# Optimization experiments

Measured on AMD Instinct MI355X. Metric: run time of the kernel, lower is better.

The kernel has to match this reference:

```python
"""One inference step of a hybrid streaming encoder trunk (DEPTH layers, Hymba-style parallel head groups).

Each layer:
  h = RMSNorm(x); p = h @ w_in (ONE combined projection, columns split among head groups)
  group A (8 q heads / 2 kv heads, head_dim 64): sliding-window GQA with per-head QK RMS-norm, rotary (theta 1e4),
          learned per-head attention sinks; chunk-causal window = own 64-frame chunk + the 2 previous whole chunks
          (WINDOW=128 rounded up to whole chunks), evaluated in banded chunk blocks.
  group B (8 heads x 64): RWKV-7 time mixing (token shift on the projected group columns, data-dependent decay,
          in-context learning rate a, vector-valued generalised delta-rule state update, per-head GroupNorm, r*k bonus,
          low-rank sigmoid gate), per-token recurrence via lax.scan.
  x = x + concat(A, B) @ w_out   (ONE output projection)
  x = x + relu(RMSNorm(x) @ w_up)^2 @ w_down

Inputs:
  x_prompt (BATCH, SEQ, D_MODEL), positions 0..SEQ-1, no history
  x_sample (DEC_BATCH, DEC_SEQ, D_MODEL), positions PAST_LEN..PAST_LEN+DEC_SEQ-1
  cache_attn_k, cache_attn_v (DEPTH, DEC_BATCH, min(WINDOW, PAST_LEN), ATT_KV_HEADS, HEAD_DIM): newest K (post norm+rope) / V rows
  state_rwkv_wkv (DEPTH, DEC_BATCH, RWKV_HEADS, RWKV_N, RWKV_N): RWKV-7 state S[value, key]
  state_rwkv_shift (DEPTH, DEC_BATCH, RWKV_COLS): last projected RWKV-group row (token-shift buffer)
  followed by weights stacked with a leading DEPTH axis.

Returns (y_prompt, y_sample,
  prompt_k (DEPTH, BATCH, min(WINDOW, SEQ), ATT_KV_HEADS, HEAD_DIM), prompt_v (same),
  prompt_wkv (DEPTH, BATCH, RWKV_HEADS, RWKV_N, RWKV_N), prompt_shift (DEPTH, BATCH, RWKV_COLS),
  sample_k (DEPTH, DEC_BATCH, DEC_SEQ, ATT_KV_HEADS, HEAD_DIM), sample_v (same),
  sample_wkv (DEPTH, DEC_BATCH, RWKV_HEADS, RWKV_N, RWKV_N), sample_shift (DEPTH, DEC_BATCH, RWKV_COLS)).
"""
import jax, jax.numpy as jnp
from jax import lax

D_MODEL = 1024
BATCH = 32
SEQ = 2048
DEPTH = 1
DEC_BATCH = 32
DEC_SEQ = 16
PAST_LEN = 4096

CHUNK = 64
WINDOW = 128
WIN_CHUNKS = WINDOW // CHUNK
HEAD_DIM = 64
ATT_HEADS = 8
ATT_KV_HEADS = 2
ATT_GROUP = ATT_HEADS // ATT_KV_HEADS
ATT_SCALE = HEAD_DIM ** -0.5
ROPE_THETA = 10000.0
RWKV_HEADS = 8
RWKV_N = 64
RWKV_W = RWKV_HEADS * RWKV_N
DECAY_LORA = 64
AAA_LORA = 64
GATE_LORA = 160
D_FF = 4 * D_MODEL
ATT_Q = ATT_HEADS * HEAD_DIM
ATT_KV = ATT_KV_HEADS * HEAD_DIM
ATT_COLS = ATT_Q + 2 * ATT_KV
RWKV_COLS = 3 * RWKV_W + DECAY_LORA + AAA_LORA + GATE_LORA
IN_COLS = ATT_COLS + RWKV_COLS
MIX_W = ATT_Q + RWKV_W
RWKV_SPLITS = (RWKV_W, 2 * RWKV_W, 3 * RWKV_W, 3 * RWKV_W + DECAY_LORA, 3 * RWKV_W + DECAY_LORA + AAA_LORA)
NORM_EPS = 1e-6
GN_EPS = 64e-5


def _rms(x, g, eps=NORM_EPS):
    xf = x.astype(jnp.float32)
    y = xf * lax.rsqrt(jnp.mean(xf * xf, axis=-1, keepdims=True) + eps)
    return (y * g.astype(jnp.float32)).astype(x.dtype)


def _rope(x, pos):
    half = HEAD_DIM // 2
    inv = ROPE_THETA ** (-jnp.arange(half, dtype=jnp.float32) / half)
    ang = pos.astype(jnp.float32)[:, None] * inv[None, :]
    cos = jnp.cos(ang)[:, None, :]
    sin = jnp.sin(ang)[:, None, :]
    xf = x.astype(jnp.float32)
    x1, x2 = xf[..., :half], xf[..., half:]
    return jnp.concatenate([x1 * cos - x2 * sin, x2 * cos + x1 * sin], axis=-1).astype(x.dtype)


def _sink_probs(s, sink):
    m = jnp.maximum(jnp.max(s, axis=-1), sink)
    p = jnp.exp(s - m[..., None])
    denom = jnp.sum(p, axis=-1) + jnp.exp(sink - m)
    return p / denom[..., None]


def _swa_prompt(q, k, v, sinks):
    B, S = q.shape[:2]
    nc = S // CHUNK
    span = (WIN_CHUNKS + 1) * CHUNK
    qb = q.reshape(B, nc, CHUNK, ATT_KV_HEADS, ATT_GROUP, HEAD_DIM)
    pad = ((0, 0), (WIN_CHUNKS * CHUNK, 0), (0, 0), (0, 0))
    kp = jnp.pad(k, pad).reshape(B, nc + WIN_CHUNKS, CHUNK, ATT_KV_HEADS, HEAD_DIM)
    vp = jnp.pad(v, pad).reshape(B, nc + WIN_CHUNKS, CHUNK, ATT_KV_HEADS, HEAD_DIM)
    kb = jnp.concatenate([kp[:, j:j + nc] for j in range(WIN_CHUNKS + 1)], axis=2)
    vb = jnp.concatenate([vp[:, j:j + nc] for j in range(WIN_CHUNKS + 1)], axis=2)
    s = jnp.einsum('bnqkgd,bnskd->bnkgqs', qb, kb, preferred_element_type=jnp.float32) * ATT_SCALE
    key_chunk = jnp.arange(nc)[:, None] + jnp.arange(span)[None, :] // CHUNK - WIN_CHUNKS
    s = jnp.where((key_chunk >= 0)[None, :, None, None, None, :], s, -jnp.inf)
    sink = sinks.reshape(ATT_KV_HEADS, ATT_GROUP)[:, :, None].astype(jnp.float32)
    pr = _sink_probs(s, sink)
    o = jnp.einsum('bnkgqs,bnskd->bnqkgd', pr.astype(vb.dtype), vb, preferred_element_type=jnp.float32)
    return o.reshape(B, S, ATT_Q).astype(q.dtype)


def _swa_sample(q, k_all, v_all, sinks):
    B, T = q.shape[:2]
    qg = q.reshape(B, T, ATT_KV_HEADS, ATT_GROUP, HEAD_DIM)
    s = jnp.einsum('btkgd,bskd->bkgts', qg, k_all, preferred_element_type=jnp.float32) * ATT_SCALE
    sink = sinks.reshape(ATT_KV_HEADS, ATT_GROUP)[:, :, None].astype(jnp.float32)
    pr = _sink_probs(s, sink)
    o = jnp.einsum('bkgts,bskd->btkgd', pr.astype(v_all.dtype), v_all, preferred_element_type=jnp.float32)
    return o.reshape(B, T, ATT_Q).astype(q.dtype)


def _wkv_scan(r, w, k, v, a, b, s0):
    def step(S, inp):
        r_t, w_t, k_t, v_t, a_t, b_t = inp
        sa = jnp.einsum('bhij,bhj->bhi', S, a_t)
        S = S * w_t[:, :, None, :] + sa[..., None] * b_t[:, :, None, :] + v_t[..., None] * k_t[:, :, None, :]
        y = jnp.einsum('bhij,bhj->bhi', S, r_t)
        return S, y
    xs = tuple(jnp.moveaxis(t, 1, 0) for t in (r, w, k, v, a, b))
    s_last, ys = lax.scan(step, s0.astype(jnp.float32), xs)
    return jnp.moveaxis(ys, 0, 1), s_last


def _rwkv(p_rw, shift_prev, wkv0, shift_mu, decay_w0, decay_w2, iclr_a0, iclr_a2, gate_g2,
          k_k, k_a, r_k, lnx_g, lnx_b):
    B, T = p_rw.shape[:2]
    f32 = jnp.float32
    prev = jnp.concatenate([shift_prev[:, None, :].astype(p_rw.dtype), p_rw[:, :-1]], axis=1)
    xs = p_rw + (prev - p_rw) * shift_mu
    r, k, v, wd, ad, gd = jnp.split(xs, RWKV_SPLITS, axis=-1)
    w = -jax.nn.softplus(-(decay_w0 + jnp.tanh(wd) @ decay_w2)) - 0.5
    a = jax.nn.sigmoid(iclr_a0 + ad @ iclr_a2)
    g = jax.nn.sigmoid(gd) @ gate_g2
    heads = lambda t: t.reshape(B, T, RWKV_HEADS, RWKV_N).astype(f32)
    kk = heads(k * k_k)
    kk = kk / jnp.maximum(jnp.sqrt(jnp.sum(kk * kk, axis=-1, keepdims=True)), 1e-12)
    k = k * (1 + (a - 1) * k_a)
    rh, kh, vh, ah = heads(r), heads(k), heads(v), heads(a)
    decay = jnp.exp(-jnp.exp(heads(w)))
    y, wkv = _wkv_scan(rh, decay, kh, vh, -kk, kk * ah, wkv0)
    mu = jnp.mean(y, axis=-1, keepdims=True)
    var = jnp.mean(jnp.square(y - mu), axis=-1, keepdims=True)
    y = ((y - mu) * lax.rsqrt(var + GN_EPS)).reshape(B, T, RWKV_W) * lnx_g.astype(f32) + lnx_b.astype(f32)
    bonus = jnp.sum(rh * kh * r_k.astype(f32), axis=-1, keepdims=True) * vh
    y = (y + bonus.reshape(B, T, RWKV_W)) * g.astype(f32)
    return y.astype(p_rw.dtype), wkv, p_rw[:, -1]


def _layer(x, pos, k_past, v_past, shift_prev, wkv0, ln1_g, w_in, q_norm_g, k_norm_g, attn_sinks,
           shift_mu, decay_w0, decay_w2, iclr_a0, iclr_a2, gate_g2, k_k, k_a, r_k, lnx_g, lnx_b,
           w_out, ln2_g, w_up, w_down):
    B, T, _ = x.shape
    h = _rms(x, ln1_g)
    p = h @ w_in
    q, k, v, p_rw = jnp.split(p, (ATT_Q, ATT_Q + ATT_KV, ATT_COLS), axis=-1)
    q = _rope(_rms(q.reshape(B, T, ATT_HEADS, HEAD_DIM), q_norm_g), pos)
    k = _rope(_rms(k.reshape(B, T, ATT_KV_HEADS, HEAD_DIM), k_norm_g), pos)
    v = v.reshape(B, T, ATT_KV_HEADS, HEAD_DIM)
    if k_past is None:
        att = _swa_prompt(q, k, v, attn_sinks)
        rows = min(WINDOW, T)
        new_k, new_v = k[:, T - rows:], v[:, T - rows:]
    else:
        k_all = jnp.concatenate([k_past.astype(k.dtype), k], axis=1)
        v_all = jnp.concatenate([v_past.astype(v.dtype), v], axis=1)
        att = _swa_sample(q, k_all, v_all, attn_sinks)
        new_k, new_v = k, v
    rw, wkv, shift_last = _rwkv(p_rw, shift_prev, wkv0, shift_mu, decay_w0, decay_w2, iclr_a0, iclr_a2,
                                gate_g2, k_k, k_a, r_k, lnx_g, lnx_b)
    x = x + jnp.concatenate([att, rw], axis=-1) @ w_out
    u = jax.nn.relu(_rms(x, ln2_g) @ w_up)
    x = x + (u * u) @ w_down
    return x, new_k, new_v, wkv, shift_last


def setup_inputs(seed: int = 0) -> dict:
    key = jax.random.key(seed)
    ks = iter(jax.random.split(key, 32))
    nrm = lambda shape, scale: jax.random.normal(next(ks), shape, jnp.float32) * scale
    L = DEPTH
    kv_rows = min(WINDOW, PAST_LEN)
    return {
        'x_prompt': nrm((BATCH, SEQ, D_MODEL), 1.0),
        'x_sample': nrm((DEC_BATCH, DEC_SEQ, D_MODEL), 1.0),
        'cache_attn_k': nrm((L, DEC_BATCH, kv_rows, ATT_KV_HEADS, HEAD_DIM), 1.0),
        'cache_attn_v': nrm((L, DEC_BATCH, kv_rows, ATT_KV_HEADS, HEAD_DIM), 1.0),
        'state_rwkv_wkv': nrm((L, DEC_BATCH, RWKV_HEADS, RWKV_N, RWKV_N), 0.3),
        'state_rwkv_shift': nrm((L, DEC_BATCH, RWKV_COLS), 1.0),
        'ln1_g': 1.0 + nrm((L, D_MODEL), 0.02),
        'w_in': nrm((L, D_MODEL, IN_COLS), D_MODEL ** -0.5),
        'q_norm_g': 1.0 + nrm((L, HEAD_DIM), 0.02),
        'k_norm_g': 1.0 + nrm((L, HEAD_DIM), 0.02),
        'attn_sinks': nrm((L, ATT_HEADS), 0.5),
        'shift_mu': jax.random.uniform(next(ks), (L, RWKV_COLS), jnp.float32),
        'decay_w0': -1.0 + nrm((L, RWKV_W), 0.5),
        'decay_w2': nrm((L, DECAY_LORA, RWKV_W), 0.5 * DECAY_LORA ** -0.5),
        'iclr_a0': nrm((L, RWKV_W), 0.3),
        'iclr_a2': nrm((L, AAA_LORA, RWKV_W), 0.5 * AAA_LORA ** -0.5),
        'gate_g2': nrm((L, GATE_LORA, RWKV_W), GATE_LORA ** -0.5),
        'k_k': 0.85 + nrm((L, RWKV_W), 0.02),
        'k_a': 1.0 + nrm((L, RWKV_W), 0.02),
        'r_k': nrm((L, RWKV_HEADS, RWKV_N), 0.1),
        'lnx_g': 1.0 + nrm((L, RWKV_W), 0.02),
        'lnx_b': nrm((L, RWKV_W), 0.02),
        'w_out': nrm((L, MIX_W, D_MODEL), MIX_W ** -0.5),
        'ln2_g': 1.0 + nrm((L, D_MODEL), 0.02),
        'w_up': nrm((L, D_MODEL, D_FF), D_MODEL ** -0.5),
        'w_down': nrm((L, D_FF, D_MODEL), D_FF ** -0.5),
    }


def reference(x_prompt, x_sample, cache_attn_k, cache_attn_v, state_rwkv_wkv, state_rwkv_shift,
              ln1_g, w_in, q_norm_g, k_norm_g, attn_sinks, shift_mu, decay_w0, decay_w2, iclr_a0, iclr_a2,
              gate_g2, k_k, k_a, r_k, lnx_g, lnx_b, w_out, ln2_g, w_up, w_down):
    Bp, Tp = x_prompt.shape[:2]
    Bs, Ts = x_sample.shape[:2]
    pos_p = jnp.arange(Tp)
    pos_s = PAST_LEN + jnp.arange(Ts)
    hp, hs = x_prompt, x_sample
    p_k, p_v, p_wkv, p_shift = [], [], [], []
    s_k, s_v, s_wkv, s_shift = [], [], [], []
    for l in range(DEPTH):
        lw = (ln1_g[l], w_in[l], q_norm_g[l], k_norm_g[l], attn_sinks[l], shift_mu[l], decay_w0[l],
              decay_w2[l], iclr_a0[l], iclr_a2[l], gate_g2[l], k_k[l], k_a[l], r_k[l], lnx_g[l], lnx_b[l],
              w_out[l], ln2_g[l], w_up[l], w_down[l])
        zero_shift = jnp.zeros((Bp, RWKV_COLS), hp.dtype)
        zero_wkv = jnp.zeros((Bp, RWKV_HEADS, RWKV_N, RWKV_N), jnp.float32)
        hp, a1, a2, a3, a4 = _layer(hp, pos_p, None, None, zero_shift, zero_wkv, *lw)
        hs, b1, b2, b3, b4 = _layer(hs, pos_s, cache_attn_k[l], cache_attn_v[l], state_rwkv_shift[l],
                                    state_rwkv_wkv[l], *lw)
        p_k.append(a1); p_v.append(a2); p_wkv.append(a3); p_shift.append(a4)
        s_k.append(b1); s_v.append(b2); s_wkv.append(b3); s_shift.append(b4)
    return (hp, hs, jnp.stack(p_k), jnp.stack(p_v), jnp.stack(p_wkv), jnp.stack(p_shift),
            jnp.stack(s_k), jnp.stack(s_v), jnp.stack(s_wkv), jnp.stack(s_shift))
```

## Files before the change

### kernel.hip

```cpp
#include <hip/hip_runtime.h>
#include <hip/hip_cooperative_groups.h>
#include <cstdio>
#include <cstdint>
namespace cg = cooperative_groups;

#ifndef MK_N_LAUNCHES
#define MK_N_LAUNCHES 1
#endif

#define GAS __attribute__((address_space(1)))
#define LAS __attribute__((address_space(3)))
typedef unsigned short bf16_t;
typedef short bf16x8 __attribute__((ext_vector_type(8)));
typedef short s16x4 __attribute__((ext_vector_type(4)));
typedef float f32x2 __attribute__((ext_vector_type(2)));
typedef float f32x4 __attribute__((ext_vector_type(4)));
typedef float f32x16 __attribute__((ext_vector_type(16)));
typedef unsigned u32x2 __attribute__((ext_vector_type(2)));
typedef unsigned u32x4 __attribute__((ext_vector_type(4)));
typedef __bf16 bf16v2 __attribute__((ext_vector_type(2)));
#define DI __device__ __forceinline__

constexpr int D_MODEL = 1024, SEQ = 2048, BATCH = 32, DEC_SEQ = 16;
constexpr int MP = BATCH * SEQ;
constexpr int MS = BATCH * DEC_SEQ;
constexpr int MT = MP + MS;
constexpr int IN_COLS = 2592, IN_PAD = 2816;
constexpr int RW_COLS = 1824, D_FF = 4096;
constexpr int NPOS = SEQ + DEC_SEQ;

constexpr size_t O_PK = 67633152, O_PV = 68157440, O_PW = 68681728, O_PS = 69730304, O_SK = 69788672, O_SV = 69854208, O_SW = 69919744, O_SS = 70968320;

constexpr size_t al256(size_t x) { return (x + 255) & ~(size_t)255; }
constexpr size_t WS_WIN = 0;
constexpr size_t WS_WOUT = WS_WIN + (size_t)IN_PAD * 1024 * 2;
constexpr size_t WS_WUP = WS_WOUT + (size_t)1024 * 1024 * 2;
constexpr size_t WS_WDN = WS_WUP + (size_t)4096 * 1024 * 2;
constexpr size_t WS_W2T = WS_WDN + (size_t)4096 * 1024 * 2;
constexpr size_t WS_A2T = WS_W2T + 512 * 64 * 2;
constexpr size_t WS_G2T = WS_A2T + 512 * 64 * 2;
constexpr size_t WS_ROPE = al256(WS_G2T + 512 * 160 * 2);
constexpr size_t WS_SSQ = al256(WS_ROPE + (size_t)NPOS * 64 * 4);
constexpr size_t WS_X1B = al256(WS_SSQ + (size_t)MT * 16 * 4);
constexpr size_t WS_H = al256(WS_X1B + (size_t)MT * 1024 * 2);
constexpr size_t WS_Q = WS_H + (size_t)MT * 1024 * 2;
constexpr size_t WS_K = WS_Q + (size_t)MT * 512 * 2;
constexpr size_t WS_V = WS_K + (size_t)MT * 128 * 2;
constexpr size_t WS_PRW = WS_V + (size_t)MT * 128 * 2;
constexpr size_t WS_MIX = WS_PRW + (size_t)MT * RW_COLS * 2;
constexpr size_t WS_AEND = WS_MIX + (size_t)MT * 1024 * 2;
constexpr size_t WS_U = WS_H;
static_assert(WS_U + (size_t)MT * 4096 * 2 <= WS_AEND, "U overlay");
constexpr size_t WS_CTL = al256(WS_AEND);
constexpr size_t CTL_BYTES = 16384;
constexpr int SPLIT_OUT = 4, SPLIT_DN = 16;
constexpr size_t WS_SLAB = WS_CTL + CTL_BYTES;
constexpr size_t WS_END = WS_SLAB + (size_t)SPLIT_DN * MS * 1024 * 4;
static_assert(WS_END <= (size_t)1 << 30, "workspace");

constexpr int LDS_BYTES = 163840;

DI unsigned pk2(float lo, float hi) { f32x2 v = {lo, hi}; return __builtin_bit_cast(unsigned, __builtin_convertvector(v, bf16v2)); }
DI float bf2f(unsigned short b) { return __builtin_bit_cast(float, (unsigned)b << 16); }
DI float bflo(unsigned w) { return __builtin_bit_cast(float, w << 16); }
DI float bfhi(unsigned w) { return __builtin_bit_cast(float, w & 0xffff0000u); }
DI u32x4 pk8(f32x4 a, f32x4 b) { u32x4 w; w.x = pk2(a[0], a[1]); w.y = pk2(a[2], a[3]); w.z = pk2(b[0], b[1]); w.w = pk2(b[2], b[3]); return w; }
DI float wave_sum(float v) {
#pragma unroll
    for (int o = 1; o < 64; o <<= 1) v += __shfl_xor(v, o);
    return v;
}
template <int CTRL> DI float dpp_f(float x) { return __builtin_bit_cast(float, __builtin_amdgcn_mov_dpp(__builtin_bit_cast(int, x), CTRL, 0xf, 0xf, true)); }
DI float quad_sum(float x) { x += dpp_f<0xB1>(x); x += dpp_f<0x4E>(x); return x; }
DI float oct_sum(float x) { x = quad_sum(x); x += dpp_f<0x141>(x); return x; }
#define LDS_WAIT() asm volatile("s_waitcnt lgkmcnt(0)" ::: "memory")
DI int lane_id() { int x; asm volatile("v_mbcnt_lo_u32_b32 %0, -1, 0\n\tv_mbcnt_hi_u32_b32 %0, -1, %0" : "=v"(x)); return x; }

namespace pg8 {
constexpr int BM = 256, BK = 64, HALF = 128, HTB = HALF * BK * 2, STAGE_BYTES = 8 * HTB, NXCD = 8, WGM = 8;
__host__ __device__ __forceinline__ int lds_byte(int r, int c) { const int st = (r >> 4) * 2 + (c >> 5), rr = r & 15, cc = c & 31, ob = rr * 64 + cc * 2; return st * 1024 + (ob ^ (((ob >> 9) & 1) << 5)); }
__host__ __device__ __forceinline__ void stage_rc(int b, int& R, int& C) { const int st = b / 1024, sb = b % 1024, swz = sb ^ (((sb >> 9) & 1) << 5); R = (st >> 1) * 16 + swz / 64; C = (st & 1) * 32 + (swz % 64) / 2; }
struct Unit { int pm, pn, k0, nk, slab; };
struct Gemm { const bf16_t* A; const bf16_t* Bt; int M, N, K; };
struct StaticOrder {
    int nM, nMm, nN, nwg, ntail, S, nkt, G, c;
    __host__ __device__ void init(int M, int N, int K, int G_, int c_, int Mmain = 0, int S_ = 1) {
        nM = M / BM; nN = N / BM; nkt = K / BK; G = G_; c = c_;
        nMm = Mmain ? Mmain / BM : nM; S = S_; nwg = nMm * nN; ntail = (nM - nMm) * nN * S;
    }
    __host__ __device__ bool next(int i, Unit& u) const {
        const long L = (long)i * G + c; if (L >= nwg + ntail) return false;
        const bool tail = L >= nwg;
        const int e = tail ? (int)(L - nwg) : 0;
        int wgid = tail ? 0 : (int)L; { const int q = nwg / NXCD, r = nwg % NXCD, xcd = wgid % NXCD, off = wgid / NXCD; wgid = (xcd < r ? xcd * (q + 1) : r * (q + 1) + (xcd - r) * q) + off; }
        const int nig = WGM * nN, gid = wgid / nig, fm = gid * WGM, gsz = (nMm - fm) < WGM ? (nMm - fm) : WGM;
        const int mpm = fm + ((wgid % nig) % gsz), mpn = (wgid % nig) / gsz;
        const int tsl = e % S, tnk = nkt / S;
        u.pm = tail ? nMm + e / (nN * S) : mpm; u.pn = tail ? (e / S) % nN : mpn;
        u.slab = tail ? tsl : -1; u.nk = tail ? tnk : nkt; u.k0 = tail ? tsl * tnk : 0;
        return true;
    }
};
template <class Epi, class Sched, bool ALIGN_EPI = true, bool SP2 = true>
__device__ __forceinline__ void gemm_phase(LAS unsigned char* lds, const Gemm g, const Sched& S, const Epi& E, int kwid) {
    const int lane = lane_id(), wid = kwid, tid = wid * 64 + lane, wr = wid >> 2, wc = wid & 3, fr = lane & 15, fq = lane >> 4;
    const int K = g.K;
    unsigned voffA[2];
#pragma unroll
    for (int i = 0; i < 2; ++i) { int R, C; stage_rc(tid * 16 + i * 8192, R, C); voffA[i] = (unsigned)(R * K + C) * 2u; }
    const size_t kstep = (size_t)(BK * 2);
    const size_t hstep = (size_t)HALF * K * 2;
    const size_t tstep = 2 * hstep;
    const unsigned ldsw = (unsigned)wid * 1024u;
    const int aoff = lds_byte(wr * 64 + fr, fq * 8), boff = lds_byte(wc * 32 + fr, fq * 8);
#define PG8_SA(b, h) (((b) * 2 + (h)) * HTB)
#define PG8_SB(b, h) ((4 + (b) * 2 + (h)) * HTB)
#define PG8_STAGE(bufoff, gbase, voff) do { _Pragma("unroll") for (int _i = 0; _i < 2; ++_i) \
        __builtin_amdgcn_global_load_lds((const unsigned*)((const char*)(gbase) + (voff)[_i]), (LAS unsigned*)(lds + (bufoff) + ldsw + _i * 8192), 16, 0, 0); } while (0)
#define PG8_LDA(dst, b, h) do { _Pragma("unroll") for (int m = 0; m < 4; ++m) _Pragma("unroll") for (int k = 0; k < 2; ++k) dst[m][k] = *(const LAS bf16x8*)(lds + PG8_SA(b, h) + aoff + m * 2048 + k * 1024); } while (0)
#define PG8_LDB(dst, b, h) do { _Pragma("unroll") for (int n = 0; n < 2; ++n) _Pragma("unroll") for (int k = 0; k < 2; ++k) dst[n][k] = *(const LAS bf16x8*)(lds + PG8_SB(b, h) + boff + n * 2048 + k * 1024); } while (0)
#define PG8_MMA(ai, bj, At, Bt) do { __builtin_amdgcn_s_setprio(1); _Pragma("unroll") for (int m = 0; m < 4; ++m) _Pragma("unroll") for (int n = 0; n < 2; ++n) _Pragma("unroll") for (int k = 0; k < 2; ++k) \
        acc[ai][bj][m][n] = __builtin_amdgcn_mfma_f32_16x16x32_bf16(Bt[n][k], At[m][k], acc[ai][bj][m][n], 0, 0, 0); __builtin_amdgcn_s_setprio(0); } while (0)
#define PG8_WAIT_V(n) asm volatile("s_waitcnt vmcnt(" #n ")" ::: "memory")
#define PG8_WAIT_L(n) asm volatile("s_waitcnt lgkmcnt(" #n ")" ::: "memory")
#define PG8_BAR __builtin_amdgcn_s_barrier()
#define PG8_SCHED __builtin_amdgcn_sched_barrier(0)
    Unit cur, nxt; int ui = 0;
    if (!S.next(0, cur)) return;
    f32x4 acc[2][2][4][2];
#pragma unroll
    for (int a = 0; a < 2; ++a)
#pragma unroll
        for (int b = 0; b < 2; ++b)
#pragma unroll
            for (int m = 0; m < 4; ++m)
#pragma unroll
                for (int n = 0; n < 2; ++n) acc[a][b][m][n] = (f32x4){0.f, 0.f, 0.f, 0.f};
    bf16x8 At[4][2], B0[2][2], B1[2][2];
    const char* cA = (const char*)g.A + (size_t)cur.pm * tstep + (size_t)cur.k0 * kstep; const char* cB = (const char*)g.Bt + (size_t)cur.pn * tstep + (size_t)cur.k0 * kstep;
    if constexpr (SP2) {
        PG8_STAGE(PG8_SB(0, 0), cB, voffA); PG8_STAGE(PG8_SB(0, 1), cB + hstep, voffA); PG8_STAGE(PG8_SA(0, 0), cA, voffA); PG8_STAGE(PG8_SA(0, 1), cA + hstep, voffA);
        if (wr == 1) PG8_BAR;
        PG8_WAIT_V(2); PG8_BAR;
        PG8_STAGE(PG8_SB(1, 0), cB + kstep, voffA); PG8_STAGE(PG8_SA(1, 0), cA + kstep, voffA); PG8_STAGE(PG8_SB(1, 1), cB + hstep + kstep, voffA);
        PG8_WAIT_V(6); PG8_BAR;
    } else {
        PG8_STAGE(PG8_SB(0, 0), cB, voffA); PG8_STAGE(PG8_SA(0, 0), cA, voffA); PG8_STAGE(PG8_SB(0, 1), cB + hstep, voffA); PG8_STAGE(PG8_SA(0, 1), cA + hstep, voffA);
        if (wr == 1) PG8_BAR;
        PG8_WAIT_V(4); PG8_BAR;
        PG8_STAGE(PG8_SB(1, 0), cB + kstep, voffA); PG8_STAGE(PG8_SA(1, 0), cA + kstep, voffA); PG8_STAGE(PG8_SB(1, 1), cB + hstep + kstep, voffA);
        PG8_WAIT_V(6); PG8_BAR;
    }
    for (;;) {
        const bool has_next = S.next(ui + 1, nxt);
        const char* nA = has_next ? (const char*)g.A + (size_t)nxt.pm * tstep + (size_t)nxt.k0 * kstep : cA; const char* nB = has_next ? (const char*)g.Bt + (size_t)nxt.pn * tstep + (size_t)nxt.k0 * kstep : cB;
        const int nt = cur.nk;
        for (int t = 0; t < nt; t += 2) {
            const bool last = (t == nt - 2);
            const char* a1 = cA + (size_t)(t + 1) * kstep;
            const char* a2 = last ? nA : cA + (size_t)(t + 2) * kstep; const char* b2 = last ? nB : cB + (size_t)(t + 2) * kstep;
            const char* a3 = a2 + kstep; const char* b3 = b2 + kstep;
            if constexpr (SP2) {
            PG8_LDB(B0, 0, 0); PG8_LDB(B1, 0, 1); PG8_SCHED; PG8_LDA(At, 0, 0); PG8_STAGE(PG8_SA(1, 1), a1 + hstep, voffA);
            PG8_WAIT_V(8); PG8_WAIT_L(0); PG8_BAR; PG8_MMA(0, 0, At, B0); PG8_MMA(0, 1, At, B1); PG8_BAR; PG8_SCHED;
            PG8_LDA(At, 0, 1); PG8_STAGE(PG8_SB(0, 0), b2, voffA); PG8_STAGE(PG8_SB(0, 1), b2 + hstep, voffA); PG8_STAGE(PG8_SA(0, 0), a2, voffA);
            PG8_WAIT_V(8); PG8_WAIT_L(0); PG8_BAR; PG8_MMA(1, 0, At, B0); PG8_MMA(1, 1, At, B1); PG8_BAR; PG8_SCHED;
            PG8_LDB(B0, 1, 0); PG8_LDB(B1, 1, 1); PG8_SCHED; PG8_LDA(At, 1, 0); PG8_STAGE(PG8_SA(0, 1), a2 + hstep, voffA);
            PG8_WAIT_V(8); PG8_WAIT_L(0); PG8_BAR; PG8_MMA(0, 0, At, B0); PG8_MMA(0, 1, At, B1); PG8_BAR; PG8_SCHED;
            PG8_LDA(At, 1, 1); PG8_STAGE(PG8_SB(1, 0), b3, voffA); PG8_STAGE(PG8_SB(1, 1), b3 + hstep, voffA); PG8_STAGE(PG8_SA(1, 0), a3, voffA);
            PG8_WAIT_V(8); PG8_WAIT_L(0); PG8_BAR; PG8_MMA(1, 0, At, B0); PG8_MMA(1, 1, At, B1); PG8_BAR; PG8_SCHED;
            } else {
            PG8_LDB(B0, 0, 0); PG8_SCHED; PG8_LDA(At, 0, 0); PG8_STAGE(PG8_SA(1, 1), a1 + hstep, voffA);
            PG8_WAIT_L(8); PG8_BAR; PG8_WAIT_L(0); PG8_MMA(0, 0, At, B0); PG8_BAR; PG8_SCHED;
            PG8_LDB(B1, 0, 1); PG8_STAGE(PG8_SB(0, 0), b2, voffA);
            PG8_BAR; PG8_WAIT_L(0); PG8_MMA(0, 1, At, B1); PG8_BAR;
            PG8_LDA(At, 0, 1); PG8_STAGE(PG8_SA(0, 0), a2, voffA);
            PG8_BAR; PG8_WAIT_L(0); PG8_MMA(1, 0, At, B0); PG8_BAR; PG8_SCHED;
            PG8_STAGE(PG8_SB(0, 1), b2 + hstep, voffA);
            PG8_WAIT_V(6); PG8_BAR; PG8_MMA(1, 1, At, B1); PG8_BAR;
            PG8_LDB(B0, 1, 0); PG8_SCHED; PG8_LDA(At, 1, 0); PG8_STAGE(PG8_SA(0, 1), a2 + hstep, voffA);
            PG8_WAIT_L(8); PG8_BAR; PG8_WAIT_L(0); PG8_MMA(0, 0, At, B0); PG8_BAR; PG8_SCHED;
            PG8_LDB(B1, 1, 1); PG8_STAGE(PG8_SB(1, 0), b3, voffA);
            PG8_BAR; PG8_WAIT_L(0); PG8_MMA(0, 1, At, B1); PG8_BAR;
            PG8_LDA(At, 1, 1); PG8_STAGE(PG8_SA(1, 0), a3, voffA);
            PG8_BAR; PG8_WAIT_L(0); PG8_MMA(1, 0, At, B0); PG8_BAR; PG8_SCHED;
            PG8_STAGE(PG8_SB(1, 1), b3 + hstep, voffA);
            PG8_WAIT_V(6); PG8_BAR; PG8_MMA(1, 1, At, B1); PG8_BAR;
            }
        }
        if constexpr (ALIGN_EPI) { if (wr == 0) PG8_BAR; }
        E(acc, cur, wr, wc, fr, fq);
        if (!has_next) break;
#pragma unroll
        for (int a = 0; a < 2; ++a)
#pragma unroll
            for (int b = 0; b < 2; ++b)
#pragma unroll
                for (int m = 0; m < 4; ++m)
#pragma unroll
                    for (int n = 0; n < 2; ++n) acc[a][b][m][n] = (f32x4){0.f, 0.f, 0.f, 0.f};
        cur = nxt; cA = nA; cB = nB; ++ui;
        if constexpr (ALIGN_EPI) { if (wr == 1) PG8_BAR; }
    }
    PG8_WAIT_V(0);
    if constexpr (!ALIGN_EPI) { if (wr == 0) PG8_BAR; }
    PG8_BAR;
#undef PG8_SA
#undef PG8_SB
#undef PG8_STAGE
#undef PG8_LDA
#undef PG8_LDB
#undef PG8_MMA
#undef PG8_WAIT_V
#undef PG8_WAIT_L
#undef PG8_BAR
#undef PG8_SCHED
}
}

enum { MAP_NAT = 0, MAP_A = 1, MAP_B = 2 };
DI int rowmap(int mode, int c) {
    if (mode == MAP_NAT) return c;
    if (mode == MAP_A) { const int rem = c & 31; return (c & ~31) + 16 * ((rem >> 2) & 1) + 4 * (rem >> 3) + (rem & 3); }
    const int rem = c & 255; return (c & ~255) + 128 * ((rem >> 5) & 1) + 32 * (rem >> 6) + 16 * ((rem >> 2) & 1) + 4 * ((rem >> 3) & 3) + (rem & 3);
}

struct EpiIn {
    GAS bf16_t* Q; GAS bf16_t* Kb; GAS bf16_t* Vb; GAS bf16_t* PRW; GAS float* out; const GAS float* rope; const GAS float* qg; const GAS float* kg;
    DI void operator()(const f32x4 (&acc)[2][2][4][2], const pg8::Unit& u, int wr, int wc, int fr, int fq) const {
        const int H = u.pn * 4 + wc;
        const int row0 = u.pm * 256 + wr * 64 + fr;
        if (H < 10) {
            const bool isq = H < 8;
            const GAS float* g = isq ? qg : kg;
            f32x4 gv[2][2];
#pragma unroll
            for (int bj = 0; bj < 2; ++bj)
#pragma unroll
                for (int n = 0; n < 2; ++n) gv[bj][n] = *(const GAS f32x4*)(g + 32 * bj + 8 * fq + 4 * n);
#pragma unroll
            for (int ai = 0; ai < 2; ++ai)
#pragma unroll
                for (int m = 0; m < 4; ++m) {
                    const int row = row0 + ai * 128 + m * 16;
                    float ss = 0.f;
#pragma unroll
                    for (int bj = 0; bj < 2; ++bj)
#pragma unroll
                        for (int n = 0; n < 2; ++n) { const f32x4 x = acc[ai][bj][m][n]; ss += (x[0] * x[0] + x[1] * x[1]) + (x[2] * x[2] + x[3] * x[3]); }
                    ss += __shfl_xor(ss, 16); ss += __shfl_xor(ss, 32);
                    float rinv = __builtin_amdgcn_rsqf(ss * (1.f / 64.f) + 1e-6f);
                    if (isq) rinv *= 0.125f;
                    const bool samp = row >= MP;
                    const int rs = row - MP;
                    const int b = samp ? (rs >> 4) : (row >> 11), t = samp ? (rs & 15) : (row & 2047);
                    const int pi = samp ? (SEQ + t) : t;
                    const GAS float* rp = rope + (size_t)pi * 64 + 8 * fq;
                    f32x4 o1[2], o2[2];
#pragma unroll
                    for (int n = 0; n < 2; ++n) {
                        const f32x4 c4 = *(const GAS f32x4*)(rp + 4 * n), s4 = *(const GAS f32x4*)(rp + 32 + 4 * n);
                        const f32x4 x1 = acc[ai][0][m][n] * rinv * gv[0][n], x2 = acc[ai][1][m][n] * rinv * gv[1][n];
                        o1[n] = x1 * c4 - x2 * s4; o2[n] = x2 * c4 + x1 * s4;
                    }
                    if (isq) {
                        GAS bf16_t* qp = Q + (size_t)row * 512 + 64 * H + 8 * fq;
                        *(GAS u32x4*)qp = pk8(o1[0], o1[1]); *(GAS u32x4*)(qp + 32) = pk8(o2[0], o2[1]);
                    } else {
                        const int kvh = H - 8;
                        GAS bf16_t* kp = Kb + (size_t)row * 128 + 64 * kvh + 8 * fq;
                        *(GAS u32x4*)kp = pk8(o1[0], o1[1]); *(GAS u32x4*)(kp + 32) = pk8(o2[0], o2[1]);
                        if (samp || t >= SEQ - 128) {
                            GAS float* op = samp ? out + O_SK + ((size_t)(b * 16 + t) * 2 + kvh) * 64 + 8 * fq : out + O_PK + ((size_t)(b * 128 + (t - (SEQ - 128))) * 2 + kvh) * 64 + 8 * fq;
                            *(GAS f32x4*)op = o1[0]; *(GAS f32x4*)(op + 4) = o1[1]; *(GAS f32x4*)(op + 32) = o2[0]; *(GAS f32x4*)(op + 36) = o2[1];
                        }
                    }
                }
        } else if (H < 12) {
            const int kvh = H - 10;
#pragma unroll
            for (int ai = 0; ai < 2; ++ai)
#pragma unroll
                for (int m = 0; m < 4; ++m) {
                    const int row = row0 + ai * 128 + m * 16;
                    const bool samp = row >= MP;
                    const int rs = row - MP;
                    const int b = samp ? (rs >> 4) : (row >> 11), t = samp ? (rs & 15) : (row & 2047);
                    GAS bf16_t* vp = Vb + (size_t)row * 128 + 64 * kvh + 8 * fq;
                    *(GAS u32x4*)vp = pk8(acc[ai][0][m][0], acc[ai][0][m][1]); *(GAS u32x4*)(vp + 32) = pk8(acc[ai][1][m][0], acc[ai][1][m][1]);
                    if (samp || t >= SEQ - 128) {
                        GAS float* op = samp ? out + O_SV + ((size_t)(b * 16 + t) * 2 + kvh) * 64 + 8 * fq : out + O_PV + ((size_t)(b * 128 + (t - (SEQ - 128))) * 2 + kvh) * 64 + 8 * fq;
                        *(GAS f32x4*)op = acc[ai][0][m][0]; *(GAS f32x4*)(op + 4) = acc[ai][0][m][1]; *(GAS f32x4*)(op + 32) = acc[ai][1][m][0]; *(GAS f32x4*)(op + 36) = acc[ai][1][m][1];
                    }
                }
        } else {
            const int cr0 = (H - 12) * 64 + 8 * fq;
#pragma unroll
            for (int ai = 0; ai < 2; ++ai)
#pragma unroll
                for (int m = 0; m < 4; ++m) {
                    const int row = row0 + ai * 128 + m * 16;
                    const bool samp = row >= MP;
                    const int rs = row - MP;
                    const int b = samp ? (rs >> 4) : (row >> 11), t = samp ? (rs & 15) : (row & 2047);
                    const bool lastrow = samp ? (t == DEC_SEQ - 1) : (t == SEQ - 1);
#pragma unroll
                    for (int bj = 0; bj < 2; ++bj) {
                        const int cr = cr0 + 32 * bj;
                        if (cr < RW_COLS) {
                            *(GAS u32x4*)(PRW + (size_t)row * RW_COLS + cr) = pk8(acc[ai][bj][m][0], acc[ai][bj][m][1]);
                            if (lastrow) { GAS float* op = out + (samp ? O_SS : O_PS) + (size_t)b * RW_COLS + cr; *(GAS f32x4*)op = acc[ai][bj][m][0]; *(GAS f32x4*)(op + 4) = acc[ai][bj][m][1]; }
                        }
                    }
                }
        }
    }
};
DI void store_slab(GAS float* slab, const f32x4 (&acc)[2][2][4][2], const pg8::Unit& u, int wr, int wc, int fr, int fq) {
    const int row0 = (u.pm * 256 - MP) + wr * 64 + fr, col0 = u.pn * 256 + wc * 32 + 4 * fq;
    GAS float* base = slab + (size_t)u.slab * MS * 1024;
#pragma unroll
    for (int ai = 0; ai < 2; ++ai)
#pragma unroll
        for (int m = 0; m < 4; ++m) {
            const size_t off = (size_t)(row0 + ai * 128 + m * 16) * 1024 + col0;
#pragma unroll
            for (int bj = 0; bj < 2; ++bj)
#pragma unroll
                for (int n = 0; n < 2; ++n) *(GAS f32x4*)(base + off + bj * 128 + n * 16) = acc[ai][bj][m][n];
        }
}
struct EpiOut {
    const GAS float* xp; const GAS float* xs; GAS float* out; GAS bf16_t* X1B; GAS float* SSQ; GAS float* slab;
    DI void operator()(const f32x4 (&acc)[2][2][4][2], const pg8::Unit& u, int wr, int wc, int fr, int fq) const {
        if (u.slab >= 0) { store_slab(slab, acc, u, wr, wc, fr, fq); return; }
        const int row0 = u.pm * 256 + wr * 64 + fr, col0 = u.pn * 256 + wc * 32 + 4 * fq;
        const GAS float* xin = (u.pm < 256) ? xp : xs - (size_t)MP * 1024;
#pragma unroll
        for (int ai = 0; ai < 2; ++ai)
#pragma unroll
            for (int m = 0; m < 4; ++m) {
                const int row = row0 + ai * 128 + m * 16; const size_t off = (size_t)row * 1024 + col0;
                float ss = 0.f;
#pragma unroll
                for (int bj = 0; bj < 2; ++bj)
#pragma unroll
                    for (int n = 0; n < 2; ++n) {
                        const f32x4 o = *(const GAS f32x4*)(xin + off + bj * 128 + n * 16) + acc[ai][bj][m][n];
                        u32x2 w; w.x = pk2(o[0], o[1]); w.y = pk2(o[2], o[3]);
                        *(GAS u32x2*)(X1B + off + bj * 128 + n * 16) = w;
                        ss += (o[0] * o[0] + o[1] * o[1]) + (o[2] * o[2] + o[3] * o[3]);
                    }
                ss += __shfl_xor(ss, 16); ss += __shfl_xor(ss, 32);
                if (fq == 0) SSQ[(size_t)row * 16 + u.pn * 4 + wc] = ss;
            }
    }
};
struct EpiUp {
    const GAS float* SSQ; GAS bf16_t* U;
    DI void operator()(const f32x4 (&acc)[2][2][4][2], const pg8::Unit& u, int wr, int wc, int fr, int fq) const {
        const int row0 = u.pm * 256 + wr * 64 + fr, col0 = u.pn * 256 + wc * 32 + 8 * fq;
#pragma unroll
        for (int ai = 0; ai < 2; ++ai)
#pragma unroll
            for (int m = 0; m < 4; ++m) {
                const int row = row0 + ai * 128 + m * 16;
                const GAS f32x4* sp = (const GAS f32x4*)(SSQ + (size_t)row * 16);
                const f32x4 a = sp[0], b = sp[1], c = sp[2], d = sp[3];
                const f32x4 t4 = (a + b) + (c + d);
                const float tot = (t4[0] + t4[1]) + (t4[2] + t4[3]);
                const float s2 = 1.0f / (tot * (1.f / 1024.f) + 1e-6f);
#pragma unroll
                for (int bj = 0; bj < 2; ++bj) {
                    f32x4 v0 = acc[ai][bj][m][0], v1 = acc[ai][bj][m][1];
#pragma unroll
                    for (int j = 0; j < 4; ++j) { const float r0 = fmaxf(v0[j], 0.f), r1 = fmaxf(v1[j], 0.f); v0[j] = r0 * r0 * s2; v1[j] = r1 * r1 * s2; }
                    *(GAS u32x4*)(U + (size_t)row * D_FF + col0 + bj * 128) = pk8(v0, v1);
                }
            }
    }
};
struct EpiDown {
    GAS float* out; GAS float* slab; const GAS bf16_t* X1B;
    DI void operator()(const f32x4 (&acc)[2][2][4][2], const pg8::Unit& u, int wr, int wc, int fr, int fq) const {
        if (u.slab >= 0) { store_slab(slab, acc, u, wr, wc, fr, fq); return; }
        const int row0 = u.pm * 256 + wr * 64 + fr, col0 = u.pn * 256 + wc * 32 + 4 * fq;
#pragma unroll
        for (int ai = 0; ai < 2; ++ai)
#pragma unroll
            for (int m = 0; m < 4; ++m) {
                const size_t off = (size_t)(row0 + ai * 128 + m * 16) * 1024 + col0;
#pragma unroll
                for (int bj = 0; bj < 2; ++bj)
#pragma unroll
                    for (int n = 0; n < 2; ++n) { const u32x2 w = *(const GAS u32x2*)(X1B + off + bj * 128 + n * 16);
                        *(GAS f32x4*)(out + off + bj * 128 + n * 16) = (f32x4){bflo(w.x), bfhi(w.x), bflo(w.y), bfhi(w.y)} + acc[ai][bj][m][n]; }
            }
    }
};

DI void p0_transpose_item(const GAS float* W, int K, int N, GAS bf16_t* WT, int mode, const GAS float* kscale, LAS float* scr, int item, int lane) {
    const int nblk = N / 32, kb = item / nblk, nb = item % nblk, k0 = 64 * kb, n0 = 32 * nb;
#pragma unroll 8
    for (int i = 0; i < 32; ++i) { const int kk = 2 * i + (lane >> 5); float v = W[(size_t)(k0 + kk) * N + n0 + (lane & 31)]; if (kscale) v *= kscale[k0 + kk]; scr[kk * 33 + (lane & 31)] = v; }
    LDS_WAIT();
    const int c = lane & 7;
#pragma unroll
    for (int j = 0; j < 4; ++j) { const int n = (lane >> 3) + 8 * j; const LAS float* s = scr + (8 * c) * 33 + n;
        u32x4 o; o.x = pk2(s[0 * 33], s[1 * 33]); o.y = pk2(s[2 * 33], s[3 * 33]); o.z = pk2(s[4 * 33], s[5 * 33]); o.w = pk2(s[6 * 33], s[7 * 33]);
        *(GAS u32x4*)(WT + (size_t)rowmap(mode, n0 + n) * K + k0 + 8 * c) = o; }
    LDS_WAIT();
}
DI void sincos_d(double x, double& s, double& c) {
    const double TWO_PI = 6.283185307179586476925287;
    const double n = __builtin_rint(x * (1.0 / TWO_PI));
    const double r = x - n * TWO_PI, r2 = r * r;
    double ps = 1.0, pc = 1.0;
#pragma unroll
    for (int k = 14; k >= 1; --k) { ps = 1.0 - ps * r2 / (double)((2 * k) * (2 * k + 1)); pc = 1.0 - pc * r2 / (double)((2 * k - 1) * (2 * k)); }
    s = r * ps; c = pc;
}

struct Params { const float* in[26]; float* out; unsigned char* ws; int ph_lo, ph_hi; };

DI void phase0(const Params& p, LAS unsigned char* lds, int G, int kwid) {
    const int lane = lane_id(), wave = kwid, tid = wave * 64 + lane;
    const int gw = blockIdx.x * 8 + wave, NGW = G * 8;
    LAS float* scr = (LAS float*)(lds + wave * 8704);
    unsigned char* ws = p.ws;
    const GAS float* w_in = (const GAS float*)p.in[7]; const GAS float* w_out = (const GAS float*)p.in[22]; const GAS float* w_up = (const GAS float*)p.in[24]; const GAS float* w_dn = (const GAS float*)p.in[25];
    const GAS float* ln2 = (const GAS float*)p.in[23];
    constexpr int I_IN = 16 * (IN_COLS / 32), I_OUT = 16 * 32, I_UP = 16 * 128, I_DN = 64 * 32, NITEMS = I_IN + I_OUT + I_UP + I_DN;
    for (int it = gw; it < NITEMS; it += NGW) {
        int r = it;
        if (r < I_IN) { p0_transpose_item(w_in, 1024, IN_COLS, (GAS bf16_t*)(ws + WS_WIN), MAP_B, nullptr, scr, r, lane); continue; } r -= I_IN;
        if (r < I_OUT) { p0_transpose_item(w_out, 1024, 1024, (GAS bf16_t*)(ws + WS_WOUT), MAP_NAT, nullptr, scr, r, lane); continue; } r -= I_OUT;
        if (r < I_UP) { p0_transpose_item(w_up, 1024, 4096, (GAS bf16_t*)(ws + WS_WUP), MAP_A, ln2, scr, r, lane); continue; } r -= I_UP;
        p0_transpose_item(w_dn, 4096, 1024, (GAS bf16_t*)(ws + WS_WDN), MAP_NAT, nullptr, scr, r, lane);
    }
    const int gt = blockIdx.x * 512 + tid, NGT = G * 512;
    for (int i = gt; i < (IN_PAD - IN_COLS) * 128; i += NGT) { const int c = IN_COLS + i / 128; *(GAS u32x4*)((GAS bf16_t*)(ws + WS_WIN) + (size_t)rowmap(MAP_B, c) * 1024 + (i % 128) * 8) = (u32x4){0u, 0u, 0u, 0u}; }
    { const GAS float* w2 = (const GAS float*)p.in[13]; const GAS float* a2 = (const GAS float*)p.in[15]; const GAS float* g2 = (const GAS float*)p.in[16];
      GAS bf16_t* W2T = (GAS bf16_t*)(ws + WS_W2T); GAS bf16_t* A2T = (GAS bf16_t*)(ws + WS_A2T); GAS bf16_t* G2T = (GAS bf16_t*)(ws + WS_G2T);
      for (int i = gt; i < 512 * 32; i += NGT) { const int n = i >> 5, k2 = (i & 31) * 2;
          *(GAS unsigned*)(W2T + n * 64 + k2) = pk2(w2[k2 * 512 + n], w2[(k2 + 1) * 512 + n]);
          *(GAS unsigned*)(A2T + n * 64 + k2) = pk2(a2[k2 * 512 + n], a2[(k2 + 1) * 512 + n]); }
      for (int i = gt; i < 512 * 80; i += NGT) { const int n = i / 80, k2 = (i % 80) * 2; *(GAS unsigned*)(G2T + n * 160 + k2) = pk2(g2[k2 * 512 + n], g2[(k2 + 1) * 512 + n]); } }
    { GAS float* rope = (GAS float*)(ws + WS_ROPE);
      for (int i = gt; i < NPOS * 32; i += NGT) { const int pi = i >> 5, f = i & 31; const int pos = pi < SEQ ? pi : 4096 + (pi - SEQ);
          const float inv = (float)exp(-(double)f * (9.210340371976182736 / 32.0));
          const float ang = (float)pos * inv;
          double s, c; sincos_d((double)ang, s, c);
          rope[(size_t)pi * 64 + f] = (float)c; rope[(size_t)pi * 64 + 32 + f] = (float)s; } }
    { const GAS float* g1 = (const GAS float*)p.in[6]; GAS bf16_t* Hh = (GAS bf16_t*)(ws + WS_H);
      f32x4 gv[4];
#pragma unroll
      for (int j = 0; j < 4; ++j) gv[j] = *((const GAS f32x4*)g1 + lane + 64 * j);
      for (int m = gw; m < MT; m += NGW) {
          const GAS float* xrow = (m < MP) ? (const GAS float*)p.in[0] + (size_t)m * 1024 : (const GAS float*)p.in[1] + (size_t)(m - MP) * 1024;
          const GAS f32x4* xr = (const GAS f32x4*)xrow + lane;
          f32x4 v[4]; float s = 0.f;
#pragma unroll
          for (int j = 0; j < 4; ++j) { v[j] = xr[64 * j]; s += (v[j][0] * v[j][0] + v[j][1] * v[j][1]) + (v[j][2] * v[j][2] + v[j][3] * v[j][3]); }
          const float rinv = __builtin_amdgcn_rsqf(wave_sum(s) * (1.f / 1024.f) + 1e-6f);
          GAS u32x2* o8 = (GAS u32x2*)(Hh + (size_t)m * 1024) + lane;
#pragma unroll
          for (int j = 0; j < 4; ++j) { const f32x4 y = v[j] * rinv * gv[j]; u32x2 w; w.x = pk2(y[0], y[1]); w.y = pk2(y[2], y[3]); o8[64 * j] = w; }
      } }
}

constexpr int KS_STRIDE = 144;
constexpr int VT_STRIDE = 392;
constexpr int VT_OFF = 192 * KS_STRIDE;
#define MFMA32(a, b, c) __builtin_amdgcn_mfma_f32_32x32x16_bf16((a), (b), (c), 0, 0, 0)

DI void attn_store_kv(LAS unsigned char* lds, int row, int ch, u32x4 kv, u32x4 vv) {
    *(LAS u32x4*)(lds + row * KS_STRIDE + ch * 16) = kv;
    LAS unsigned short* vt = (LAS unsigned short*)(lds + VT_OFF + (8 * ch) * VT_STRIDE + row * 2);
    const unsigned w[4] = {vv.x, vv.y, vv.z, vv.w};
#pragma unroll
    for (int i = 0; i < 4; ++i) { vt[(2 * i) * (VT_STRIDE / 2)] = (unsigned short)(w[i] & 0xffffu); vt[(2 * i + 1) * (VT_STRIDE / 2)] = (unsigned short)(w[i] >> 16); }
}
DI void attn_wave(LAS unsigned char* lds, const GAS bf16_t* qptr  , GAS bf16_t* optr, float sink, int kt0, int nkt, bool mask_last_half, bool do_store, int lane) {
    const int r = lane & 31, h = lane >> 5;
    bf16x8 qf[4];
#pragma unroll
    for (int ks = 0; ks < 4; ++ks) qf[ks] = *(const GAS bf16x8*)(qptr + 16 * ks + 8 * h);
    f32x16 st[6];
#pragma unroll
    for (int kt = 0; kt < 6; ++kt) {
#pragma unroll
        for (int i = 0; i < 16; ++i) st[kt][i] = 0.f;
        if (kt >= kt0 && kt < nkt) {
#pragma unroll
            for (int ks = 0; ks < 4; ++ks) { const bf16x8 kf = *(const LAS bf16x8*)(lds + (32 * kt + r) * KS_STRIDE + (16 * ks + 8 * h) * 2); st[kt] = MFMA32(kf, qf[ks], st[kt]); }
        }
    }
    float mx = sink;
#pragma unroll
    for (int kt = 0; kt < 6; ++kt) if (kt >= kt0 && kt < nkt) {
#pragma unroll
        for (int i = 0; i < 16; ++i) { const bool dead = mask_last_half && kt == nkt - 1 && i >= 8; if (!dead) mx = fmaxf(mx, st[kt][i]); }
    }
    mx = fmaxf(mx, __shfl_xor(mx, 32));
    float l = 0.f;
#pragma unroll
    for (int kt = 0; kt < 6; ++kt) if (kt >= kt0 && kt < nkt) {
#pragma unroll
        for (int i = 0; i < 16; ++i) { const bool dead = mask_last_half && kt == nkt - 1 && i >= 8; const float pv = dead ? 0.f : __expf(st[kt][i] - mx); st[kt][i] = pv; l += pv; }
    }
    l += __shfl_xor(l, 32);
    const float inv = 1.0f / (l + __expf(sink - mx));
    f32x16 ot[2];
#pragma unroll
    for (int dt = 0; dt < 2; ++dt)
#pragma unroll
        for (int i = 0; i < 16; ++i) ot[dt][i] = 0.f;
#pragma unroll
    for (int kt = 0; kt < 6; ++kt) if (kt >= kt0 && kt < nkt) {
#pragma unroll
        for (int s = 0; s < 2; ++s) {
            u32x4 pw; pw.x = pk2(st[kt][8 * s], st[kt][8 * s + 1]); pw.y = pk2(st[kt][8 * s + 2], st[kt][8 * s + 3]); pw.z = pk2(st[kt][8 * s + 4], st[kt][8 * s + 5]); pw.w = pk2(st[kt][8 * s + 6], st[kt][8 * s + 7]);
            const bf16x8 pf = __builtin_bit_cast(bf16x8, pw);
#pragma unroll
            for (int dt = 0; dt < 2; ++dt) {
                const LAS unsigned char* vp = lds + VT_OFF + (32 * dt + r) * VT_STRIDE + (32 * kt + 16 * s + 4 * h) * 2;
                const u32x2 v0 = *(const LAS u32x2*)vp, v1 = *(const LAS u32x2*)(vp + 16);
                u32x4 vw; vw.x = v0.x; vw.y = v0.y; vw.z = v1.x; vw.w = v1.y;
                ot[dt] = MFMA32(__builtin_bit_cast(bf16x8, vw), pf, ot[dt]);
            }
        }
    }
    if (do_store) {
#pragma unroll
        for (int dt = 0; dt < 2; ++dt)
#pragma unroll
            for (int rg = 0; rg < 4; ++rg) {
                u32x2 w; w.x = pk2(ot[dt][4 * rg] * inv, ot[dt][4 * rg + 1] * inv); w.y = pk2(ot[dt][4 * rg + 2] * inv, ot[dt][4 * rg + 3] * inv);
                *(GAS u32x2*)(optr + 32 * dt + 8 * rg + 4 * h) = w;
            }
    }
}
DI void attn_phase(const Params& p, LAS unsigned char* lds, int G, int kwid) {
    const int lane = lane_id(), wid = kwid, tid = wid * 64 + lane;
    unsigned char* ws = p.ws;
    const GAS bf16_t* Q = (const GAS bf16_t*)(ws + WS_Q); const GAS bf16_t* Kb = (const GAS bf16_t*)(ws + WS_K); const GAS bf16_t* Vb = (const GAS bf16_t*)(ws + WS_V);
    GAS bf16_t* MIX = (GAS bf16_t*)(ws + WS_MIX);
    const GAS float* sinks = (const GAS float*)p.in[10];
    constexpr int NPI = BATCH * 32 * 2, NSI = BATCH * 2;
    for (int it = blockIdx.x; it < NPI + NSI; it += G) {
        __syncthreads();
        if (it < NPI) {
            const int g = it & 1, n = (it >> 1) & 31, b = it >> 6;
            const int kt0 = n >= 2 ? 0 : (2 - n) * 2;
            const int krow0 = b * SEQ + 64 * (n - 2);
#pragma unroll
            for (int i = 0; i < 3; ++i) {
                const int cid = tid + 512 * i, row = cid >> 3, ch = cid & 7;
                if (row >= 32 * kt0) {
                    const size_t go = (size_t)(krow0 + row) * 128 + 64 * g + 8 * ch;
                    attn_store_kv(lds, row, ch, *(const GAS u32x4*)(Kb + go), *(const GAS u32x4*)(Vb + go));
                }
            }
            __syncthreads();
            const int hq = 4 * g + (wid >> 1);
            const int qrow = b * SEQ + 64 * n + 32 * (wid & 1) + (lane & 31);
            attn_wave(lds, Q + (size_t)qrow * 512 + 64 * hq, MIX + (size_t)qrow * 1024 + 64 * hq, sinks[hq], kt0, 6, false, true, lane);
        } else {
            const int si = it - NPI, g = si & 1, b = si >> 1;
            const GAS float* ck = (const GAS float*)p.in[2]; const GAS float* cv = (const GAS float*)p.in[3];
#pragma unroll
            for (int i = 0; i < 3; ++i) {
                const int cid = tid + 512 * i, row = cid >> 3, ch = cid & 7;
                if (row < 160) {
                    u32x4 kv = {0u, 0u, 0u, 0u}, vv = {0u, 0u, 0u, 0u};
                    if (row < 128) {
                        const size_t go = ((size_t)(b * 128 + row) * 2 + g) * 64 + 8 * ch;
                        kv = pk8(*(const GAS f32x4*)(ck + go), *(const GAS f32x4*)(ck + go + 4)); vv = pk8(*(const GAS f32x4*)(cv + go), *(const GAS f32x4*)(cv + go + 4));
                    } else if (row < 144) {
                        const size_t go = (size_t)(MP + b * 16 + (row - 128)) * 128 + 64 * g + 8 * ch;
                        kv = *(const GAS u32x4*)(Kb + go); vv = *(const GAS u32x4*)(Vb + go);
                    }
                    attn_store_kv(lds, row, ch, kv, vv);
                }
            }
            __syncthreads();
            if (wid < 4) {
                const int hq = 4 * g + wid;
                const int qrow = MP + b * 16 + (lane & 15);
                attn_wave(lds, Q + (size_t)qrow * 512 + 64 * hq, MIX + (size_t)qrow * 1024 + 64 * hq, sinks[hq], 0, 5, true, (lane & 31) < 16, lane);
            }
        }
    }
    __syncthreads();
}

constexpr int NHELP = 6;
constexpr int SL_AQ = 0, AQ_STR = 136;
constexpr int SL_GH = SL_AQ + 32 * AQ_STR, GH_STR = 48;
constexpr int SL_VT = SL_GH + 32 * GH_STR, T_STR = 48;
constexpr int SL_KT = SL_VT + 64 * T_STR;
constexpr int SL_BT = SL_KT + 64 * T_STR, BT_STR = 40;
constexpr int SL_WV = SL_BT + 64 * BT_STR;
constexpr int SL_PB = SL_WV + 256;
constexpr int SL_BON = SL_PB + 16 * 128 * 2;
constexpr int SLOT_BYTES = SL_BON + 64;
constexpr int RW_SLOTS = 0;
constexpr int RW_LW2 = RW_SLOTS + NHELP * SLOT_BYTES;
constexpr int RW_LA2 = RW_LW2 + 64 * 144;
constexpr int RW_LG2 = RW_LA2 + 64 * 144;
constexpr int RW_CV = RW_LG2 + 64 * 336;
constexpr int RW_MUL = RW_CV + 10 * 64 * 4;
constexpr int RW_FLG = RW_MUL + 288 * 4;
constexpr int RW_END = RW_FLG + 3 * 8 * 4;
static_assert(RW_END <= LDS_BYTES - 16, "rwkv LDS");
enum { CV_W0 = 0, CV_A0, CV_KK, CV_KA, CV_RK, CV_LG, CV_LB, CV_MR, CV_MK, CV_MV };
#define MFMA16(a, b, c) __builtin_amdgcn_mfma_f32_16x16x32_bf16((a), (b), (c), 0, 0, 0)

struct RwSeq { const GAS bf16_t* prw; const GAS bf16_t* act; const GAS float* shift0; const GAS float* wkv0; GAS float* wkv_out; GAS bf16_t* mix; int ntok; int h; };

DI void unpk8(u32x4 w, float (&o)[8]) { o[0] = bflo(w.x); o[1] = bfhi(w.x); o[2] = bflo(w.y); o[3] = bfhi(w.y); o[4] = bflo(w.z); o[5] = bfhi(w.z); o[6] = bflo(w.w); o[7] = bfhi(w.w); }
DI unsigned dpp_shr1_u(unsigned x) { return (unsigned)__builtin_amdgcn_update_dpp(0, (int)x, 0x111, 0xf, 0xf, true); }
template <int CTRL> DI float dpp_shr_f(float x) { return __builtin_bit_cast(float, __builtin_amdgcn_update_dpp(0, __builtin_bit_cast(int, x), CTRL, 0xf, 0xf, true)); }
DI void flag_wait(volatile LAS unsigned* f, unsigned v) { unsigned sp = 0; while (*f < v) { __builtin_amdgcn_s_sleep(1); if (++sp > (1u << 24)) break; } asm volatile("" ::: "memory"); }
DI void flag_set(volatile LAS unsigned* f, unsigned v, int ln) { asm volatile("s_waitcnt vmcnt(0) lgkmcnt(0)" ::: "memory"); if (ln == 0) *f = v; }
DI bf16x8 pack8f(const float (&x)[8]) { u32x4 w; w.x = pk2(x[0], x[1]); w.y = pk2(x[2], x[3]); w.z = pk2(x[4], x[5]); w.w = pk2(x[6], x[7]); return __builtin_bit_cast(bf16x8, w); }

DI void lora_act_pass(const Params& p, int G, int kwid) {
    const GAS bf16_t* PRW = (const GAS bf16_t*)(p.ws + WS_PRW); GAS bf16_t* ACTB = (GAS bf16_t*)(p.ws + WS_X1B);
    const GAS float* mu = (const GAS float*)p.in[11] + 1536; const GAS float* sh = (const GAS float*)p.in[5];
    for (int i = blockIdx.x * 512 + kwid * 64 + lane_id(); i < MT * 36; i += G * 512) {
        const int row = i / 36, pc = i - row * 36, d = pc * 8;
        const bool samp = row >= MP; const int t = samp ? ((row - MP) & 15) : (row & 2047);
        float c[8], pv[8], xs[8];
        unpk8(*(const GAS u32x4*)(PRW + (size_t)row * RW_COLS + 1536 + d), c);
        if (t > 0) unpk8(*(const GAS u32x4*)(PRW + (size_t)(row - 1) * RW_COLS + 1536 + d), pv);
        else if (samp) { const GAS float* sp = sh + (size_t)((row - MP) >> 4) * RW_COLS + 1536 + d; const f32x4 a = *(const GAS f32x4*)sp, b = *(const GAS f32x4*)(sp + 4);
#pragma unroll
            for (int j = 0; j < 4; ++j) { pv[j] = a[j]; pv[4 + j] = b[j]; } }
        else {
#pragma unroll
            for (int j = 0; j < 8; ++j) pv[j] = 0.f; }
        const f32x4 m0 = *(const GAS f32x4*)(mu + d), m1 = *(const GAS f32x4*)(mu + d + 4);
#pragma unroll
        for (int j = 0; j < 8; ++j) {
            const float x = c[j] + (pv[j] - c[j]) * (j < 4 ? m0[j] : m1[j - 4]);
            xs[j] = d < 64 ? 1.0f - 2.0f * __builtin_amdgcn_rcpf(__expf(2.0f * x) + 1.0f) : (d < 128 ? x : __builtin_amdgcn_rcpf(1.0f + __expf(-x)));
        }
        u32x4 w; w.x = pk2(xs[0], xs[1]); w.y = pk2(xs[2], xs[3]); w.z = pk2(xs[4], xs[5]); w.w = pk2(xs[6], xs[7]);
        *(GAS u32x4*)(ACTB + (size_t)row * 288 + d) = w;
    }
}
DI void rw_helper_chunk(LAS unsigned char* lds, const RwSeq& sq, int m, unsigned k, int hw, int ln_) {
    int ln = ln_; asm volatile("" : "+v"(ln));
    const int tk = ln & 15, q = ln >> 4, t = 16 * m + tk;
    LAS unsigned char* sl = lds + RW_SLOTS + hw * SLOT_BYTES;
    const LAS float* CV = (const LAS float*)(lds + RW_CV);
    volatile LAS unsigned* FLG = (volatile LAS unsigned*)(lds + RW_FLG);
    const GAS bf16_t* prow = sq.prw + (size_t)t * RW_COLS;
    const bool tk0 = tk == 0;
    const GAS bf16_t* pprev = prow - RW_COLS;
    const bool gprev = tk0 && t > 0, sprev = tk0 && t == 0 && sq.shift0 != nullptr;
    f32x4 aw[4], aa[4], ag[4];
    f32x4 rr[4], kx[4];
    u32x2 vvp[4];
    float ssq = 0.f;
    {
        bf16x8 f[9]; u32x2 rraw[3][4], rbnd[3][4];
        const GAS bf16_t* arow = sq.act + (size_t)t * 288 + 8 * q;
#pragma unroll
        for (int ks = 0; ks < 9; ++ks) f[ks] = *(const GAS bf16x8*)(arow + 32 * ks);
#pragma unroll
        for (int w = 0; w < 3; ++w)
#pragma unroll
            for (int ct = 0; ct < 4; ++ct) {
                const int col = w * 512 + 64 * sq.h + 16 * ct + 4 * q;
                rraw[w][ct] = *(const GAS u32x2*)(prow + col); rbnd[w][ct] = (u32x2){0u, 0u};
                if (gprev) rbnd[w][ct] = *(const GAS u32x2*)(pprev + col);
                else if (sprev) { const f32x4 x = *(const GAS f32x4*)(sq.shift0 + col); u32x2 o; o.x = pk2(x[0], x[1]); o.y = pk2(x[2], x[3]); rbnd[w][ct] = o; }
            }
#pragma unroll
        for (int ct = 0; ct < 4; ++ct) {
            const int wrow = 16 * ct + tk;
            f32x4 x = {0.f, 0.f, 0.f, 0.f}, y = x, z = x;
#pragma unroll
            for (int ks = 0; ks < 2; ++ks) {
                x = MFMA16(*(const LAS bf16x8*)(lds + RW_LW2 + wrow * 144 + (32 * ks + 8 * q) * 2), f[ks], x);
                y = MFMA16(*(const LAS bf16x8*)(lds + RW_LA2 + wrow * 144 + (32 * ks + 8 * q) * 2), f[2 + ks], y);
            }
#pragma unroll
            for (int ks = 0; ks < 5; ++ks) z = MFMA16(*(const LAS bf16x8*)(lds + RW_LG2 + wrow * 336 + (32 * ks + 8 * q) * 2), f[4 + ks], z);
            aw[ct] = x; aa[ct] = y; ag[ct] = z;
        }
#pragma unroll
        for (int ct = 0; ct < 4; ++ct) {
            const int c = 16 * ct + 4 * q;
#pragma unroll
            for (int w = 0; w < 3; ++w) {
                u32x2 pw; pw.x = dpp_shr1_u(rraw[w][ct].x); pw.y = dpp_shr1_u(rraw[w][ct].y);
                if (tk0) pw = rbnd[w][ct];
                const f32x4 cu = (f32x4){bflo(rraw[w][ct].x), bfhi(rraw[w][ct].x), bflo(rraw[w][ct].y), bfhi(rraw[w][ct].y)};
                const f32x4 pr = (f32x4){bflo(pw.x), bfhi(pw.x), bflo(pw.y), bfhi(pw.y)};
                const f32x4 mu = *(const LAS f32x4*)(CV + (CV_MR + w) * 64 + c);
                const f32x4 xs = cu + (pr - cu) * mu;
                if (w == 0) rr[ct] = xs; else if (w == 1) kx[ct] = xs; else { u32x2 o; o.x = pk2(xs[0], xs[1]); o.y = pk2(xs[2], xs[3]); vvp[ct] = o; }
            }
            const f32x4 kkr = kx[ct] * *(const LAS f32x4*)(CV + CV_KK * 64 + c);
            ssq += (kkr[0] * kkr[0] + kkr[1] * kkr[1]) + (kkr[2] * kkr[2] + kkr[3] * kkr[3]);
        }
    }
    ssq += __shfl_xor(ssq, 16); ssq += __shfl_xor(ssq, 32);
    const float kinv = __builtin_amdgcn_rsqf(fmaxf(ssq, 1e-24f));
    flag_wait(FLG + 16 + hw, k);
    u32x2 fa2[4], fb2[4], fk2[4], fr2[4];
    u32x2 Bbp[4], Kbp[4];
    float bon = 0.f;
#pragma unroll
    for (int ct = 0; ct < 4; ++ct) {
        const int c = 16 * ct + 4 * q;
        const f32x4 w0 = *(const LAS f32x4*)(CV + CV_W0 * 64 + c), a0 = *(const LAS f32x4*)(CV + CV_A0 * 64 + c), kkc = *(const LAS f32x4*)(CV + CV_KK * 64 + c),
                    kac = *(const LAS f32x4*)(CV + CV_KA * 64 + c), rkc = *(const LAS f32x4*)(CV + CV_RK * 64 + c);
        f32x4 Bb, Kb, Wc, xa, xb, xk, xr;
#pragma unroll
        for (int j = 0; j < 4; ++j) {
            const float lw = -0.60653066f * __builtin_amdgcn_rcpf(1.0f + __expf(-(w0[j] + aw[ct][j])));
            float cl = lw;
            cl += dpp_shr_f<0x111>(cl); cl += dpp_shr_f<0x112>(cl); cl += dpp_shr_f<0x114>(cl); cl += dpp_shr_f<0x118>(cl);
            const float E = __expf(cl), Einv = __builtin_amdgcn_rcpf(E);
            const float Ep = dpp_shr_f<0x111>(E), Em1 = tk0 ? 1.0f : Ep;
            const float WC = __shfl(E, (ln & 48) | 15);
            const float sg = __builtin_amdgcn_rcpf(1.0f + __expf(-(a0[j] + aa[ct][j])));
            const float kp = kx[ct][j] * (1.0f + (sg - 1.0f) * kac[j]);
            const float ah = kx[ct][j] * kkc[j] * kinv;
            const float bt = ah * sg * Einv, kt = kp * Einv;
            xa[j] = -ah * Em1; xb[j] = bt; xk[j] = kt; xr[j] = rr[ct][j] * E;
            Bb[j] = bt * WC; Kb[j] = kt * WC; Wc[j] = WC;
            bon += rr[ct][j] * kp * rkc[j];
        }
        { u32x2 o; o.x = pk2(xa[0], xa[1]); o.y = pk2(xa[2], xa[3]); fa2[ct] = o; o.x = pk2(xb[0], xb[1]); o.y = pk2(xb[2], xb[3]); fb2[ct] = o;
          o.x = pk2(xk[0], xk[1]); o.y = pk2(xk[2], xk[3]); fk2[ct] = o; o.x = pk2(xr[0], xr[1]); o.y = pk2(xr[2], xr[3]); fr2[ct] = o;
          o.x = pk2(Bb[0], Bb[1]); o.y = pk2(Bb[2], Bb[3]); Bbp[ct] = o; o.x = pk2(Kb[0], Kb[1]); o.y = pk2(Kb[2], Kb[3]); Kbp[ct] = o; }
        if (tk0) *(LAS f32x4*)(sl + SL_WV + c * 4) = Wc;
        { u32x2 gw; gw.x = pk2(ag[ct][0], ag[ct][1]); gw.y = pk2(ag[ct][2], ag[ct][3]);
          *(LAS u32x2*)(sl + SL_PB + tk * 256 + c * 2) = gw; *(LAS u32x2*)(sl + SL_PB + tk * 256 + 128 + c * 2) = vvp[ct]; }
        { const unsigned aw2[2] = {fa2[ct].x, fa2[ct].y}, rw2[2] = {fr2[ct].x, fr2[ct].y};
#pragma unroll
          for (int j = 0; j < 4; ++j) { const int sh = (j & 1) * 16;
              *(LAS unsigned short*)(sl + SL_VT + (c + j) * T_STR + tk * 2) = (unsigned short)(aw2[j >> 1] >> sh);
              *(LAS unsigned short*)(sl + SL_KT + (c + j) * T_STR + tk * 2) = (unsigned short)(rw2[j >> 1] >> sh); } }
    }
    bon += __shfl_xor(bon, 16); bon += __shfl_xor(bon, 32);
    if (q == 0) *(LAS float*)(sl + SL_BON + tk * 4) = bon;
    f32x4 Mab, Mak, Mbr, Mkr;
    { u32x4 w_;
#define RW_FR(P, KS) (w_.x = P[2 * (KS)].x, w_.y = P[2 * (KS)].y, w_.z = P[2 * (KS) + 1].x, w_.w = P[2 * (KS) + 1].y, __builtin_bit_cast(bf16x8, w_))
      const bf16x8 fa0 = RW_FR(fa2, 0), fa1 = RW_FR(fa2, 1), fb0 = RW_FR(fb2, 0), fb1 = RW_FR(fb2, 1), fk0 = RW_FR(fk2, 0), fk1 = RW_FR(fk2, 1), fr0 = RW_FR(fr2, 0), fr1 = RW_FR(fr2, 1);
#undef RW_FR
      const f32x4 z = {0.f, 0.f, 0.f, 0.f};
      Mab = MFMA16(fb1, fa1, MFMA16(fb0, fa0, z)); Mak = MFMA16(fk1, fa1, MFMA16(fk0, fa0, z));
      Mbr = MFMA16(fb1, fr1, MFMA16(fb0, fr0, z)); Mkr = MFMA16(fk1, fr1, MFMA16(fk0, fr0, z)); }
#pragma unroll
    for (int j = 0; j < 4; ++j) { const int s_ = 4 * q + j; if (s_ >= tk) { Mab[j] = 0.f; Mak[j] = 0.f; } if (s_ > tk) { Mbr[j] = 0.f; Mkr[j] = 0.f; } }
    LAS float* MabL = (LAS float*)(sl + SL_AQ); LAS float* MakL = MabL + 256; LAS float* MbrL = MabL + 512; LAS float* TNL = MabL + 768;
#pragma unroll
    for (int j = 0; j < 4; ++j) { const int o_ = (4 * q + j) * 16 + tk; MabL[o_] = Mab[j]; MakL[o_] = Mak[j]; MbrL[o_] = Mbr[j]; }
    LDS_WAIT();
    float Y[16];
    {
        f32x4 mm[8][2];
#pragma unroll
        for (int i = 0; i < 8; ++i) { mm[i][0] = *(const LAS f32x4*)(MabL + (8 + i) * 16 + 8); mm[i][1] = *(const LAS f32x4*)(MabL + (8 + i) * 16 + 12); }
#pragma unroll
        for (int s_ = 15; s_ >= 8; --s_) { float acc = (s_ == tk) ? 1.0f : 0.0f;
#pragma unroll
            for (int u = s_ + 1; u < 16; ++u) acc += Y[u] * mm[s_ - 8][(u - 8) >> 2][(u - 8) & 3];
            Y[s_] = acc; }
    }
    {
        f32x4 mm[4][3];
#pragma unroll
        for (int i = 0; i < 4; ++i)
#pragma unroll
            for (int g4 = 0; g4 < 3; ++g4) mm[i][g4] = *(const LAS f32x4*)(MabL + (4 + i) * 16 + 4 + 4 * g4);
#pragma unroll
        for (int s_ = 7; s_ >= 4; --s_) { float acc = (s_ == tk) ? 1.0f : 0.0f;
#pragma unroll
            for (int u = s_ + 1; u < 16; ++u) acc += Y[u] * mm[s_ - 4][(u - 4) >> 2][(u - 4) & 3];
            Y[s_] = acc; }
    }
    {
        f32x4 mm[4][4];
#pragma unroll
        for (int i = 0; i < 4; ++i)
#pragma unroll
            for (int g4 = 0; g4 < 4; ++g4) mm[i][g4] = *(const LAS f32x4*)(MabL + i * 16 + 4 * g4);
#pragma unroll
        for (int s_ = 3; s_ >= 0; --s_) { float acc = (s_ == tk) ? 1.0f : 0.0f;
#pragma unroll
            for (int u = s_ + 1; u < 16; ++u) acc += Y[u] * mm[s_][u >> 2][u & 3];
            Y[s_] = acc; }
    }
    if (q == 0) {
#pragma unroll
        for (int s_ = 0; s_ < 16; ++s_) TNL[s_ * 16 + tk] = Y[s_];
    }
    LDS_WAIT();
    float mbc[16];
#pragma unroll
    for (int u = 0; u < 16; ++u) mbc[u] = MbrL[u * 16 + tk];
    f32x4 Nq;
#pragma unroll
    for (int j = 0; j < 4; ++j) {
        const LAS float* row = TNL + (4 * q + j) * 16; float acc = 0.f;
#pragma unroll
        for (int g4 = 0; g4 < 4; ++g4) { const f32x4 x = *(const LAS f32x4*)(row + 4 * g4); acc += (x[0] * mbc[4 * g4] + x[1] * mbc[4 * g4 + 1]) + (x[2] * mbc[4 * g4 + 2] + x[3] * mbc[4 * g4 + 3]); }
        Nq[j] = acc;
    }
    LDS_WAIT();
#pragma unroll
    for (int j = 0; j < 4; ++j) TNL[(4 * q + j) * 16 + tk] = Nq[j];
    LDS_WAIT();
    float Nc[16];
#pragma unroll
    for (int u = 0; u < 16; ++u) Nc[u] = TNL[u * 16 + tk];
    f32x4 Gq, Hq;
#pragma unroll
    for (int j = 0; j < 4; ++j) {
        const LAS float* row = MakL + (4 * q + j) * 16; float ag_ = 0.f, ah_ = 0.f;
#pragma unroll
        for (int g4 = 0; g4 < 4; ++g4) { const f32x4 x = *(const LAS f32x4*)(row + 4 * g4);
            ag_ += (x[0] * Y[4 * g4] + x[1] * Y[4 * g4 + 1]) + (x[2] * Y[4 * g4 + 2] + x[3] * Y[4 * g4 + 3]);
            ah_ += (x[0] * Nc[4 * g4] + x[1] * Nc[4 * g4 + 1]) + (x[2] * Nc[4 * g4 + 2] + x[3] * Nc[4 * g4 + 3]); }
        Gq[j] = ag_; Hq[j] = ah_ + Mkr[j];
    }
    bf16x8 bA, bQ;
    { float xa[8], xq[8];
#pragma unroll
      for (int e = 0; e < 8; ++e) {
          xa[e] = (q == 2) ? Y[e] : ((q == 3) ? Y[8 + e] : 0.f);
          xq[e] = (q == 2) ? Nc[e] : ((q == 3) ? Nc[8 + e] : (((q << 3) + e == tk) ? 1.0f : 0.f));
      }
      bA = pack8f(xa); bQ = pack8f(xq); }
    f32x4 dA[4], dQ[4];
#pragma unroll
    for (int ct = 0; ct < 4; ++ct) {
        const int crow = 16 * ct + tk;
        const bf16x8 af = *(const LAS bf16x8*)(sl + ((q < 2) ? SL_KT : SL_VT) + crow * T_STR + (q & 1) * 16);
        const f32x4 z = {0.f, 0.f, 0.f, 0.f};
        dA[ct] = MFMA16(af, bA, z); dQ[ct] = MFMA16(af, bQ, z);
    }
    LDS_WAIT();
#pragma unroll
    for (int ct = 0; ct < 4; ++ct) {
        u32x2 o; o.x = pk2(dA[ct][0], dA[ct][1]); o.y = pk2(dA[ct][2], dA[ct][3]); *(LAS u32x2*)(sl + SL_AQ + tk * AQ_STR + (16 * ct + 4 * q) * 2) = o;
        o.x = pk2(dQ[ct][0], dQ[ct][1]); o.y = pk2(dQ[ct][2], dQ[ct][3]); *(LAS u32x2*)(sl + SL_AQ + (16 + tk) * AQ_STR + (16 * ct + 4 * q) * 2) = o;
    }
    { u32x2 o; o.x = pk2(Gq[0], Gq[1]); o.y = pk2(Gq[2], Gq[3]); *(LAS u32x2*)(sl + SL_GH + tk * GH_STR + (4 * q) * 2) = o;
      o.x = pk2(Hq[0], Hq[1]); o.y = pk2(Hq[2], Hq[3]); *(LAS u32x2*)(sl + SL_GH + (16 + tk) * GH_STR + (4 * q) * 2) = o; }
#pragma unroll
    for (int ct = 0; ct < 4; ++ct) {
        const unsigned bw[2] = {Bbp[ct].x, Bbp[ct].y}, kw[2] = {Kbp[ct].x, Kbp[ct].y};
        const unsigned vw[2] = {vvp[ct].x, vvp[ct].y};
#pragma unroll
        for (int j = 0; j < 4; ++j) {
            const int c = 16 * ct + 4 * q + j; const int sh = (j & 1) * 16;
            *(LAS unsigned short*)(sl + SL_BT + c * BT_STR + tk * 2) = (unsigned short)(bw[j >> 1] >> sh);
            *(LAS unsigned short*)(sl + SL_KT + c * T_STR + tk * 2) = (unsigned short)(kw[j >> 1] >> sh);
            *(LAS unsigned short*)(sl + SL_VT + c * T_STR + tk * 2) = (unsigned short)(vw[j >> 1] >> sh);
        }
    }
    flag_set(FLG + hw, k + 1, ln);
}
DI void rw_post_chunk(LAS unsigned char* lds, const RwSeq& sq, int m, int hw, int lane_) {
    int lane = lane_; asm volatile("" : "+v"(lane));
    LAS unsigned char* sl = lds + RW_SLOTS + hw * SLOT_BYTES;
    const int tk = lane >> 2, cq = lane & 3, c0 = 16 * cq, t = 16 * m + tk;
    const LAS float* yb = (const LAS float*)(sl + SL_AQ) + tk * 64 + c0;
    const LAS float* CV = (const LAS float*)(lds + RW_CV);
    f32x4 y[4]; float s = 0.f;
#pragma unroll
    for (int i = 0; i < 4; ++i) { y[i] = *(const LAS f32x4*)(yb + 4 * i); s += (y[i][0] + y[i][1]) + (y[i][2] + y[i][3]); }
    const float mu = quad_sum(s) * (1.f / 64.f);
    float qv = 0.f;
#pragma unroll
    for (int i = 0; i < 4; ++i) { y[i] = y[i] - mu; qv += (y[i][0] * y[i][0] + y[i][1] * y[i][1]) + (y[i][2] * y[i][2] + y[i][3] * y[i][3]); }
    const float rs = __builtin_amdgcn_rsqf(quad_sum(qv) * (1.f / 64.f) + 64e-5f);
    const float bon = *(const LAS float*)(sl + SL_BON + tk * 4);
    const LAS bf16_t* pbp = (const LAS bf16_t*)(sl + SL_PB) + tk * 128 + c0;
    float g[16], v[16];
    { float t8[8]; unpk8(*(const LAS u32x4*)pbp, t8);
#pragma unroll
      for (int j = 0; j < 8; ++j) g[j] = t8[j];
      unpk8(*(const LAS u32x4*)(pbp + 8), t8);
#pragma unroll
      for (int j = 0; j < 8; ++j) g[8 + j] = t8[j];
      unpk8(*(const LAS u32x4*)(pbp + 64), t8);
#pragma unroll
      for (int j = 0; j < 8; ++j) v[j] = t8[j];
      unpk8(*(const LAS u32x4*)(pbp + 72), t8);
#pragma unroll
      for (int j = 0; j < 8; ++j) v[8 + j] = t8[j]; }
    f32x4 o[4];
#pragma unroll
    for (int i = 0; i < 4; ++i) {
        const f32x4 lg = *(const LAS f32x4*)(CV + CV_LG * 64 + c0 + 4 * i), lb = *(const LAS f32x4*)(CV + CV_LB * 64 + c0 + 4 * i);
#pragma unroll
        for (int j = 0; j < 4; ++j) o[i][j] = ((y[i][j] * rs) * lg[j] + lb[j] + v[4 * i + j] * bon) * g[4 * i + j];
    }
    GAS bf16_t* op = sq.mix + (size_t)t * 1024 + 512 + 64 * sq.h + c0;
    *(GAS u32x4*)op = pk8(o[0], o[1]); *(GAS u32x4*)(op + 8) = pk8(o[2], o[3]);
}
DI bf16x8 pack_acc8(const f32x16& x, int s2) {
    u32x4 w;
    if (s2 == 0) { w.x = pk2(x[0], x[1]); w.y = pk2(x[2], x[3]); w.z = pk2(x[4], x[5]); w.w = pk2(x[6], x[7]); }
    else { w.x = pk2(x[8], x[9]); w.y = pk2(x[10], x[11]); w.z = pk2(x[12], x[13]); w.w = pk2(x[14], x[15]); }
    return __builtin_bit_cast(bf16x8, w);
}
DI void rwkv_phase(const Params& p, LAS unsigned char* lds, int G, int kwid) {
    const int wid = kwid;
    unsigned char* ws = p.ws;
    volatile LAS unsigned* FLG = (volatile LAS unsigned*)(lds + RW_FLG);
    for (int it = blockIdx.x; it < 2 * BATCH * 8; it += G) {
        const bool samp = it >= BATCH * 8;
        const int bh = samp ? it - BATCH * 8 : it, b = bh >> 3, h = bh & 7;
        RwSeq sq;
        const int row0 = samp ? MP + b * DEC_SEQ : b * SEQ;
        sq.prw = (const GAS bf16_t*)(ws + WS_PRW) + (size_t)row0 * RW_COLS;
        sq.mix = (GAS bf16_t*)(ws + WS_MIX) + (size_t)row0 * 1024;
        sq.act = (const GAS bf16_t*)(ws + WS_X1B) + (size_t)row0 * 288;
        sq.shift0 = samp ? (const GAS float*)p.in[5] + (size_t)b * RW_COLS : nullptr;
        sq.wkv0 = samp ? (const GAS float*)p.in[4] + (size_t)bh * 4096 : nullptr;
        sq.wkv_out = (GAS float*)p.out + (samp ? O_SW : O_PW) + (size_t)bh * 4096;
        sq.ntok = samp ? DEC_SEQ : SEQ; sq.h = h;
        const int NC = sq.ntok / 16;
        __syncthreads();
        int td = wid * 64 + lane_id(); asm volatile("" : "+v"(td));
        { const GAS bf16_t* W2T = (const GAS bf16_t*)(ws + WS_W2T) + (size_t)(64 * h) * 64; const GAS bf16_t* A2T = (const GAS bf16_t*)(ws + WS_A2T) + (size_t)(64 * h) * 64;
          const GAS bf16_t* G2T = (const GAS bf16_t*)(ws + WS_G2T) + (size_t)(64 * h) * 160;
          { const int row = td >> 3, ch = td & 7;
            *(LAS u32x4*)(lds + RW_LW2 + row * 144 + ch * 16) = *(const GAS u32x4*)(W2T + row * 64 + ch * 8);
            *(LAS u32x4*)(lds + RW_LA2 + row * 144 + ch * 16) = *(const GAS u32x4*)(A2T + row * 64 + ch * 8); }
          for (int i = td; i < 64 * 20; i += 512) { const int row = i / 20, ch = i % 20; *(LAS u32x4*)(lds + RW_LG2 + row * 336 + ch * 16) = *(const GAS u32x4*)(G2T + row * 160 + ch * 8); }
          LAS float* CV = (LAS float*)(lds + RW_CV);
          if (td < 64) {
              const int c = 64 * h + td;
              CV[CV_W0 * 64 + td] = ((const GAS float*)p.in[12])[c]; CV[CV_A0 * 64 + td] = ((const GAS float*)p.in[14])[c];
              CV[CV_KK * 64 + td] = ((const GAS float*)p.in[17])[c]; CV[CV_KA * 64 + td] = ((const GAS float*)p.in[18])[c];
              CV[CV_RK * 64 + td] = ((const GAS float*)p.in[19])[c]; CV[CV_LG * 64 + td] = ((const GAS float*)p.in[20])[c];
              CV[CV_LB * 64 + td] = ((const GAS float*)p.in[21])[c];
              const GAS float* mu = (const GAS float*)p.in[11];
              CV[CV_MR * 64 + td] = mu[c]; CV[CV_MK * 64 + td] = mu[512 + c]; CV[CV_MV * 64 + td] = mu[1024 + c];
          }
          if (td >= 64 && td < 64 + 288) ((LAS float*)(lds + RW_MUL))[td - 64] = ((const GAS float*)p.in[11])[1536 + td - 64];
          if (td >= 384 && td < 384 + 24) FLG[td - 384] = 0u;
        }
        __syncthreads();
        if (wid == 0) {
            __builtin_amdgcn_s_setprio(3);
            int ln = lane_id(); asm volatile("" : "+v"(ln));
            const int r = ln & 31, hh = ln >> 5;
            f32x16 St[2][2];
#pragma unroll
            for (int jt = 0; jt < 2; ++jt)
#pragma unroll
                for (int nt = 0; nt < 2; ++nt)
#pragma unroll
                    for (int g4 = 0; g4 < 4; ++g4) {
                        f32x4 x = {0.f, 0.f, 0.f, 0.f};
                        if (sq.wkv0) x = *(const GAS f32x4*)(sq.wkv0 + (size_t)(32 * nt + r) * 64 + 32 * jt + 8 * g4 + 4 * hh);
                        St[jt][nt][4 * g4] = x[0]; St[jt][nt][4 * g4 + 1] = x[1]; St[jt][nt][4 * g4 + 2] = x[2]; St[jt][nt][4 * g4 + 3] = x[3];
                    }
            for (int m = 0; m < NC; ++m) {
                const int hw = m % NHELP; const unsigned k = (unsigned)(m / NHELP);
                LAS unsigned char* sl = lds + RW_SLOTS + hw * SLOT_BYTES;
                flag_wait(FLG + hw, k + 1);
                f32x16 P1[2];
#pragma unroll
                for (int nt = 0; nt < 2; ++nt)
#pragma unroll
                    for (int i = 0; i < 16; ++i) P1[nt][i] = 0.f;
#pragma unroll
                for (int jt = 0; jt < 2; ++jt)
#pragma unroll
                    for (int s2 = 0; s2 < 2; ++s2) {
                        const LAS unsigned char* ap = sl + SL_AQ + r * AQ_STR + (32 * jt + 16 * s2 + 4 * hh) * 2;
                        const u32x2 a0 = *(const LAS u32x2*)ap, a1 = *(const LAS u32x2*)(ap + 16);
                        u32x4 aw_; aw_.x = a0.x; aw_.y = a0.y; aw_.z = a1.x; aw_.w = a1.y;
                        const bf16x8 af = __builtin_bit_cast(bf16x8, aw_);
#pragma unroll
                        for (int nt = 0; nt < 2; ++nt) P1[nt] = MFMA32(af, pack_acc8(St[jt][nt], s2), P1[nt]);
                    }
                bf16x8 vf[2];
                { const bf16x8 gf = *(const LAS bf16x8*)(sl + SL_GH + r * GH_STR + hh * 16);
#pragma unroll
                  for (int nt = 0; nt < 2; ++nt) { vf[nt] = *(const LAS bf16x8*)(sl + SL_VT + (32 * nt + r) * T_STR + hh * 16); P1[nt] = MFMA32(gf, vf[nt], P1[nt]); } }
#pragma unroll
                for (int jt = 0; jt < 2; ++jt) {
                    const LAS unsigned char* bp = sl + SL_BT + (32 * jt + r) * BT_STR + (4 * hh) * 2;
                    const u32x2 b0 = *(const LAS u32x2*)bp, b1 = *(const LAS u32x2*)(bp + 16);
                    u32x4 bw_; bw_.x = b0.x; bw_.y = b0.y; bw_.z = b1.x; bw_.w = b1.y;
                    const bf16x8 bf_ = __builtin_bit_cast(bf16x8, bw_);
                    const bf16x8 kf_ = *(const LAS bf16x8*)(sl + SL_KT + (32 * jt + r) * T_STR + hh * 16);
                    f32x4 wv[4];
#pragma unroll
                    for (int g4 = 0; g4 < 4; ++g4) wv[g4] = *(const LAS f32x4*)(sl + SL_WV + (32 * jt + 8 * g4 + 4 * hh) * 4);
#pragma unroll
                    for (int nt = 0; nt < 2; ++nt) {
                        f32x16 c_;
#pragma unroll
                        for (int i = 0; i < 16; ++i) c_[i] = St[jt][nt][i] * wv[i >> 2][i & 3];
                        c_ = MFMA32(bf_, pack_acc8(P1[nt], 0), c_);
                        St[jt][nt] = MFMA32(kf_, vf[nt], c_);
                    }
                }
                asm volatile("s_waitcnt lgkmcnt(0)" ::: "memory");
#pragma unroll
                for (int nt = 0; nt < 2; ++nt)
#pragma unroll
                    for (int i = 8; i < 16; ++i) { const int t_ = (i & 3) + 8 * ((i >> 2) & 1) + 4 * hh; *(LAS float*)(sl + SL_AQ + (t_ * 64 + 32 * nt + r) * 4) = P1[nt][i]; }
                flag_set(FLG + 8 + hw, k + 1, ln);
            }
#pragma unroll
            for (int jt = 0; jt < 2; ++jt)
#pragma unroll
                for (int nt = 0; nt < 2; ++nt)
#pragma unroll
                    for (int g4 = 0; g4 < 4; ++g4)
                        *(GAS f32x4*)(sq.wkv_out + (size_t)(32 * nt + r) * 64 + 32 * jt + 8 * g4 + 4 * hh) = (f32x4){St[jt][nt][4 * g4], St[jt][nt][4 * g4 + 1], St[jt][nt][4 * g4 + 2], St[jt][nt][4 * g4 + 3]};
            __builtin_amdgcn_s_setprio(0);
        } else if (wid != 4) {
            int ln = lane_id(); asm volatile("" : "+v"(ln));
            const int hw = wid < 4 ? wid - 1 : wid - 2;
            unsigned k = 0;
            for (int m = hw; m < NC; m += NHELP, ++k) rw_helper_chunk(lds, sq, m, k, hw, ln);
        } else {
            int ln = lane_id(); asm volatile("" : "+v"(ln));
            for (int m = 0; m < NC; ++m) {
                const int hw = m % NHELP; const unsigned k = (unsigned)(m / NHELP);
                flag_wait(FLG + 8 + hw, k + 1);
                rw_post_chunk(lds, sq, m, hw, ln);
                flag_set(FLG + 16 + hw, k + 1, ln);
            }
        }
    }
    __syncthreads();
}

#define XB_TMO      128
#define XB_XCNT(j)  (256  + 64 * (j))
#define XB_XSUB(j)  (1280 + 64 * (j))
#define XB_XGEN(j)  (2304 + 64 * (j))
#define XB_TOP      3328
#define XB_TOPGEN   3392
#define XCD_BAR_WORDS 3456
#define XB_SPIN_CAP (1u << 18)

__device__ __forceinline__ unsigned xb_ld(unsigned* p)              { return __hip_atomic_load(p, __ATOMIC_RELAXED, __HIP_MEMORY_SCOPE_AGENT); }
__device__ __forceinline__ unsigned xb_add(unsigned* p, unsigned v) { return __hip_atomic_fetch_add(p, v, __ATOMIC_RELAXED, __HIP_MEMORY_SCOPE_AGENT); }
__device__ __forceinline__ unsigned xb_xcc_id() { return (unsigned)__builtin_amdgcn_s_getreg((3 << 11) | 20) & 0xFu; }
#define XB_SPIN(cond, bar) do { unsigned _sp = 0; while (cond) { __builtin_amdgcn_s_sleep(1); \
    if ((++_sp & 255u) == 0u) { if (xb_ld(&(bar)[XB_TMO])) break; if (_sp > XB_SPIN_CAP) { atomicAdd(&(bar)[XB_TMO], 1u); break; } } } } while (0)

struct XcdBarrier {
    int wid;
    unsigned* bar; unsigned x;
    volatile LAS unsigned* st;
};

__device__ __forceinline__ XcdBarrier xcd_barrier_post(unsigned* bar, volatile LAS unsigned* st, int kwid) {
    XcdBarrier b; b.wid = kwid; b.bar = bar; b.x = xb_xcc_id(); b.st = st;
    if (kwid == 0 && lane_id() == 0) (void)xb_add(&bar[XB_XCNT(b.x)], 1u);
    return b;
}
__device__ __forceinline__ void xcd_barrier_complete(unsigned* bar, unsigned x, unsigned& nloc, unsigned& nx) {
    const unsigned G = gridDim.x * gridDim.y * gridDim.z;
    unsigned sum, cnt, mine, sp = 0u;
    for (;;) {
        sum = 0u; cnt = 0u; mine = 0u;
#pragma unroll
        for (unsigned j = 0; j < 16; ++j) { const unsigned c = xb_ld(&bar[XB_XCNT(j)]); sum += c; cnt += (c > 0u) ? 1u : 0u; mine = (j == x) ? c : mine; }
        if (sum == G) break;
        __builtin_amdgcn_s_sleep(1);
        if ((++sp & 255u) == 0u) { if (xb_ld(&bar[XB_TMO])) break; if (sp > XB_SPIN_CAP) { atomicAdd(&bar[XB_TMO], 1u); break; } }
    }
    nloc = mine > 0u ? mine : 1u; nx = cnt > 0u ? cnt : 1u;
}

__device__ __forceinline__ void xcd_barrier(const XcdBarrier& b) {
    asm volatile("s_waitcnt vmcnt(0)" ::: "memory");
    __syncthreads();
    if (b.wid == 0 && lane_id() == 0) {
        unsigned* bar = b.bar;
        __builtin_amdgcn_s_waitcnt(0);
        unsigned nloc = b.st[0], nx = b.st[1];
        if (nloc == 0u) { xcd_barrier_complete(bar, b.x, nloc, nx); b.st[0] = nloc; b.st[1] = nx; }
        const unsigned old = xb_add(&bar[XB_XSUB(b.x)], 1u);
        const unsigned gen = old / nloc;
        if (old + 1u == (gen + 1u) * nloc) {
            __builtin_amdgcn_fence(__ATOMIC_RELEASE, "agent");
            asm volatile("s_waitcnt vmcnt(0)" ::: "memory");
            const unsigned og = xb_add(&bar[XB_TOP], 1u);
            const unsigned tg = og / nx;
            if (og + 1u == (tg + 1u) * nx) xb_add(&bar[XB_TOPGEN], 1u);
            else XB_SPIN(xb_ld(&bar[XB_TOPGEN]) == tg, bar);
            __builtin_amdgcn_fence(__ATOMIC_ACQUIRE, "agent");
            xb_add(&bar[XB_XGEN(b.x)], 1u);
            asm volatile("s_waitcnt vmcnt(0)" ::: "memory");
        } else {
            XB_SPIN(xb_ld(&bar[XB_XGEN(b.x)]) == gen, bar);
            __builtin_amdgcn_fence(__ATOMIC_ACQUIRE, "agent");
            asm volatile("s_waitcnt vmcnt(0)" ::: "memory");
        }
    }
    __syncthreads();
}

DI void finish_out(const Params& p, int G, int kwid) {
    const int lane = lane_id(), gw = blockIdx.x * 8 + kwid, NGW = G * 8;
    const GAS float* slab = (const GAS float*)(p.ws + WS_SLAB); const GAS float* xs = (const GAS float*)p.in[1];
    GAS float* out = (GAS float*)p.out; GAS bf16_t* X1B = (GAS bf16_t*)(p.ws + WS_X1B); GAS float* SSQ = (GAS float*)(p.ws + WS_SSQ);
    for (int r = gw; r < MS; r += NGW) {
        float ss = 0.f;
#pragma unroll
        for (int j = 0; j < 4; ++j) {
            const size_t o = (size_t)r * 1024 + 4 * lane + 256 * j;
            f32x4 v = *(const GAS f32x4*)(xs + o);
#pragma unroll
            for (int sp = 0; sp < SPLIT_OUT; ++sp) v += *(const GAS f32x4*)(slab + (size_t)sp * MS * 1024 + o);
            *(GAS f32x4*)(out + (size_t)MP * 1024 + o) = v;
            u32x2 w; w.x = pk2(v[0], v[1]); w.y = pk2(v[2], v[3]); *(GAS u32x2*)(X1B + (size_t)MP * 1024 + o) = w;
            ss += (v[0] * v[0] + v[1] * v[1]) + (v[2] * v[2] + v[3] * v[3]);
        }
        ss = wave_sum(ss);
        if (lane < 16) SSQ[(size_t)(MP + r) * 16 + lane] = lane == 0 ? ss : 0.f;
    }
}
DI void finish_down(const Params& p, int G, int kwid) {
    const GAS float* slab = (const GAS float*)(p.ws + WS_SLAB); GAS float* out = (GAS float*)p.out + (size_t)MP * 1024;
    for (int i = blockIdx.x * 512 + kwid * 64 + lane_id(); i < MS * 256; i += G * 512) {
        f32x4 v = *(const GAS f32x4*)(out + (size_t)i * 4);
#pragma unroll
        for (int sp = 0; sp < SPLIT_DN; ++sp) v += *(const GAS f32x4*)(slab + (size_t)sp * MS * 1024 + (size_t)i * 4);
        *(GAS f32x4*)(out + (size_t)i * 4) = v;
    }
}

__global__ void __launch_bounds__(512, 2) fwd_kernel(Params p) {
    extern __shared__ __attribute__((aligned(16))) unsigned char lds_raw[];
    LAS unsigned char* lds = (LAS unsigned char*)lds_raw;
    const int G = gridDim.x;
    unsigned char* ws = p.ws;
    const int lo = p.ph_lo, hi = p.ph_hi;
#define IN(k) (lo <= (k) && (k) < hi)
    const int kwid = __builtin_amdgcn_readfirstlane((int)(threadIdx.x >> 6));
    volatile LAS unsigned* bst = (volatile LAS unsigned*)(lds + LDS_BYTES - 16);
    if (threadIdx.x < 4) bst[threadIdx.x] = 0u;
    __syncthreads();
    const XcdBarrier bar = xcd_barrier_post((unsigned*)(ws + WS_CTL), bst, kwid);
#define SEAM(k) do { if (IN(k) && IN((k) + 1)) { xcd_barrier(bar); } } while (0)
    if (IN(0)) { phase0(p, lds, G, kwid); }
    SEAM(0);
    if (IN(1)) {
        pg8::Gemm g{(const bf16_t*)(ws + WS_H), (const bf16_t*)(ws + WS_WIN), MT, IN_PAD, 1024}; pg8::StaticOrder S; S.init(MT, IN_PAD, 1024, G, (int)blockIdx.x);
        EpiIn E{(GAS bf16_t*)(ws + WS_Q), (GAS bf16_t*)(ws + WS_K), (GAS bf16_t*)(ws + WS_V), (GAS bf16_t*)(ws + WS_PRW), (GAS float*)p.out, (const GAS float*)(ws + WS_ROPE), (const GAS float*)p.in[8], (const GAS float*)p.in[9]};
        pg8::gemm_phase<EpiIn, pg8::StaticOrder>(lds, g, S, E, kwid);
    }
    SEAM(1);
    if (IN(2)) { lora_act_pass(p, G, kwid); attn_phase(p, lds, G, kwid); xcd_barrier(bar); rwkv_phase(p, lds, G, kwid); }
    SEAM(2);
    if (IN(3)) {
        pg8::Gemm g{(const bf16_t*)(ws + WS_MIX), (const bf16_t*)(ws + WS_WOUT), MT, 1024, 1024}; pg8::StaticOrder S; S.init(MT, 1024, 1024, G, (int)blockIdx.x, MP, SPLIT_OUT);
        EpiOut E{(const GAS float*)p.in[0], (const GAS float*)p.in[1], (GAS float*)p.out, (GAS bf16_t*)(ws + WS_X1B), (GAS float*)(ws + WS_SSQ), (GAS float*)(ws + WS_SLAB)};
        pg8::gemm_phase<EpiOut, pg8::StaticOrder>(lds, g, S, E, kwid);
        xcd_barrier(bar);
        finish_out(p, G, kwid);
    }
    SEAM(3);
    if (IN(4)) {
        pg8::Gemm g{(const bf16_t*)(ws + WS_X1B), (const bf16_t*)(ws + WS_WUP), MT, D_FF, 1024}; pg8::StaticOrder S; S.init(MT, D_FF, 1024, G, (int)blockIdx.x);
        EpiUp E{(const GAS float*)(ws + WS_SSQ), (GAS bf16_t*)(ws + WS_U)};
        pg8::gemm_phase<EpiUp, pg8::StaticOrder>(lds, g, S, E, kwid);
    }
    SEAM(4);
    if (IN(5)) {
        pg8::Gemm g{(const bf16_t*)(ws + WS_U), (const bf16_t*)(ws + WS_WDN), MT, 1024, D_FF}; pg8::StaticOrder S; S.init(MT, 1024, D_FF, G, (int)blockIdx.x, MP, SPLIT_DN);
        EpiDown E{(GAS float*)p.out, (GAS float*)(ws + WS_SLAB), (const GAS bf16_t*)(ws + WS_X1B)};
        pg8::gemm_phase<EpiDown, pg8::StaticOrder>(lds, g, S, E, kwid);
        xcd_barrier(bar);
        finish_down(p, G, kwid);
    }
#undef IN
#undef SEAM
}

extern "C" void kernel_launch(void* const* d_in, const int* in_sizes, int n_in, void* d_out, int out_size, void* d_ws, size_t ws_size, hipStream_t stream) {
    static int grid = 0;
    if (grid == 0) {
        if (n_in != 26 || ws_size < WS_END) { fprintf(stderr, "kernel_launch: expected 26 inputs and >= %zu bytes of workspace (got %d, %zu)\n", (size_t)WS_END, n_in, ws_size); grid = -1; return; }
        int dev = 0, cus = 0, per_cu = 0;
        hipGetDevice(&dev);
        hipDeviceGetAttribute(&cus, hipDeviceAttributeMultiprocessorCount, dev);
        if (hipFuncSetAttribute((const void*)fwd_kernel, hipFuncAttributeMaxDynamicSharedMemorySize, LDS_BYTES) != hipSuccess) { fprintf(stderr, "kernel_launch: hipFuncSetAttribute failed\n"); grid = -1; return; }
        if (hipOccupancyMaxActiveBlocksPerMultiprocessor(&per_cu, (const void*)fwd_kernel, 512, LDS_BYTES) != hipSuccess || per_cu < 1) { fprintf(stderr, "kernel_launch: occupancy query failed (%d)\n", per_cu); (void)hipGetLastError(); per_cu = 1; }
        grid = cus * per_cu;
        if (grid > 256) grid = 256;
    }
    if (grid < 0) return;
    Params a{};
    for (int i = 0; i < 26; ++i) a.in[i] = (const float*)d_in[i];
    a.out = (float*)d_out; a.ws = (unsigned char*)d_ws;
#if MK_N_LAUNCHES == 1
    a.ph_lo = 0; a.ph_hi = 6;
    if (hipMemsetAsync((char*)d_ws + WS_CTL, 0, CTL_BYTES, stream) != hipSuccess) { fprintf(stderr, "kernel_launch: memset of the barrier words failed\n"); return; }
    hipLaunchKernelGGL(fwd_kernel, dim3(grid), dim3(512), LDS_BYTES, stream, a);
    { const hipError_t e = hipPeekAtLastError(); if (e != hipSuccess) fprintf(stderr, "launch failed: %s (grid %d)\n", hipGetErrorString(e), grid); }
#else
    for (int ph = 0; ph < 6; ++ph) {
        a.ph_lo = ph; a.ph_hi = ph + 1;
        hipLaunchKernelGGL(fwd_kernel, dim3(grid), dim3(512), LDS_BYTES, stream, a);
    }
#endif
}
```

Before: 2.021 ms.

## Prefetch epilogue loads, software-pipeline attention tiles, merge RWKV prompt/sample sequences

Several independent changes land together. The GEMM epilogues now batch their residual loads ahead of use. EpiUp reads a precomputed per-row sum of squares (SS1, reduced in finish_out) and uses a fast reciprocal. Attention prefetches the next item's K/V/Q into registers before computing the current tile, and sample attention gets its own loop. The RWKV phase chains each head's prompt and sample sequences into a single pass using 7 helper waves with a fused post step, and lora_act_pass handles 4 rows per thread to reuse the previous-row load. These aim to hide memory latency and cut per-item overhead, at the cost of more register pressure and more complex synchronisation.

```diff
diff --git a/kernel.hip b/kernel.hip
--- a/kernel.hip
+++ b/kernel.hip
@@ -41,7 +41,8 @@
 constexpr size_t WS_G2T = WS_A2T + 512 * 64 * 2;
 constexpr size_t WS_ROPE = al256(WS_G2T + 512 * 160 * 2);
 constexpr size_t WS_SSQ = al256(WS_ROPE + (size_t)NPOS * 64 * 4);
-constexpr size_t WS_X1B = al256(WS_SSQ + (size_t)MT * 16 * 4);
+constexpr size_t WS_SS1 = al256(WS_SSQ + (size_t)MT * 16 * 4);
+constexpr size_t WS_X1B = al256(WS_SS1 + (size_t)MT * 4);
 constexpr size_t WS_H = al256(WS_X1B + (size_t)MT * 1024 * 2);
 constexpr size_t WS_Q = WS_H + (size_t)MT * 1024 * 2;
 constexpr size_t WS_K = WS_Q + (size_t)MT * 512 * 2;
@@ -337,7 +338,14 @@
         const int row0 = u.pm * 256 + wr * 64 + fr, col0 = u.pn * 256 + wc * 32 + 4 * fq;
         const GAS float* xin = (u.pm < 256) ? xp : xs - (size_t)MP * 1024;
 #pragma unroll
-        for (int ai = 0; ai < 2; ++ai)
+        for (int ai = 0; ai < 2; ++ai) {
+            f32x4 xv[4][2][2];
+#pragma unroll
+            for (int m = 0; m < 4; ++m)
+#pragma unroll
+                for (int bj = 0; bj < 2; ++bj)
+#pragma unroll
+                    for (int n = 0; n < 2; ++n) xv[m][bj][n] = *(const GAS f32x4*)(xin + (size_t)(row0 + ai * 128 + m * 16) * 1024 + col0 + bj * 128 + n * 16);
 #pragma unroll
             for (int m = 0; m < 4; ++m) {
                 const int row = row0 + ai * 128 + m * 16; const size_t off = (size_t)row * 1024 + col0;
@@ -346,7 +354,7 @@
                 for (int bj = 0; bj < 2; ++bj)
 #pragma unroll
                     for (int n = 0; n < 2; ++n) {
-                        const f32x4 o = *(const GAS f32x4*)(xin + off + bj * 128 + n * 16) + acc[ai][bj][m][n];
+                        const f32x4 o = xv[m][bj][n] + acc[ai][bj][m][n];
                         u32x2 w; w.x = pk2(o[0], o[1]); w.y = pk2(o[2], o[3]);
                         *(GAS u32x2*)(X1B + off + bj * 128 + n * 16) = w;
                         ss += (o[0] * o[0] + o[1] * o[1]) + (o[2] * o[2] + o[3] * o[3]);
@@ -354,27 +362,29 @@
                 ss += __shfl_xor(ss, 16); ss += __shfl_xor(ss, 32);
                 if (fq == 0) SSQ[(size_t)row * 16 + u.pn * 4 + wc] = ss;
             }
+        }
     }
 };
 struct EpiUp {
-    const GAS float* SSQ; GAS bf16_t* U;
+    const GAS float* SS1; GAS bf16_t* U;
     DI void operator()(const f32x4 (&acc)[2][2][4][2], const pg8::Unit& u, int wr, int wc, int fr, int fq) const {
         const int row0 = u.pm * 256 + wr * 64 + fr, col0 = u.pn * 256 + wc * 32 + 8 * fq;
+        float s2[2][4];
+#pragma unroll
+        for (int ai = 0; ai < 2; ++ai)
+#pragma unroll
+            for (int m = 0; m < 4; ++m) s2[ai][m] = SS1[row0 + ai * 128 + m * 16];
 #pragma unroll
         for (int ai = 0; ai < 2; ++ai)
 #pragma unroll
             for (int m = 0; m < 4; ++m) {
                 const int row = row0 + ai * 128 + m * 16;
-                const GAS f32x4* sp = (const GAS f32x4*)(SSQ + (size_t)row * 16);
-                const f32x4 a = sp[0], b = sp[1], c = sp[2], d = sp[3];
-                const f32x4 t4 = (a + b) + (c + d);
-                const float tot = (t4[0] + t4[1]) + (t4[2] + t4[3]);
-                const float s2 = 1.0f / (tot * (1.f / 1024.f) + 1e-6f);
+                const float sc = __builtin_amdgcn_rcpf(s2[ai][m] * (1.f / 1024.f) + 1e-6f);
 #pragma unroll
                 for (int bj = 0; bj < 2; ++bj) {
                     f32x4 v0 = acc[ai][bj][m][0], v1 = acc[ai][bj][m][1];
 #pragma unroll
-                    for (int j = 0; j < 4; ++j) { const float r0 = fmaxf(v0[j], 0.f), r1 = fmaxf(v1[j], 0.f); v0[j] = r0 * r0 * s2; v1[j] = r1 * r1 * s2; }
+                    for (int j = 0; j < 4; ++j) { const float r0 = fmaxf(v0[j], 0.f), r1 = fmaxf(v1[j], 0.f); v0[j] = r0 * r0 * sc; v1[j] = r1 * r1 * sc; }
                     *(GAS u32x4*)(U + (size_t)row * D_FF + col0 + bj * 128) = pk8(v0, v1);
                 }
             }
@@ -385,6 +395,15 @@
     DI void operator()(const f32x4 (&acc)[2][2][4][2], const pg8::Unit& u, int wr, int wc, int fr, int fq) const {
         if (u.slab >= 0) { store_slab(slab, acc, u, wr, wc, fr, fq); return; }
         const int row0 = u.pm * 256 + wr * 64 + fr, col0 = u.pn * 256 + wc * 32 + 4 * fq;
+        u32x2 xw[2][4][2][2];
+#pragma unroll
+        for (int ai = 0; ai < 2; ++ai)
+#pragma unroll
+            for (int m = 0; m < 4; ++m)
+#pragma unroll
+                for (int bj = 0; bj < 2; ++bj)
+#pragma unroll
+                    for (int n = 0; n < 2; ++n) xw[ai][m][bj][n] = *(const GAS u32x2*)(X1B + (size_t)(row0 + ai * 128 + m * 16) * 1024 + col0 + bj * 128 + n * 16);
 #pragma unroll
         for (int ai = 0; ai < 2; ++ai)
 #pragma unroll
@@ -393,7 +412,7 @@
 #pragma unroll
                 for (int bj = 0; bj < 2; ++bj)
 #pragma unroll
-                    for (int n = 0; n < 2; ++n) { const u32x2 w = *(const GAS u32x2*)(X1B + off + bj * 128 + n * 16);
+                    for (int n = 0; n < 2; ++n) { const u32x2 w = xw[ai][m][bj][n];
                         *(GAS f32x4*)(out + off + bj * 128 + n * 16) = (f32x4){bflo(w.x), bfhi(w.x), bflo(w.y), bfhi(w.y)} + acc[ai][bj][m][n]; }
             }
     }
@@ -481,11 +500,8 @@
 #pragma unroll
     for (int i = 0; i < 4; ++i) { vt[(2 * i) * (VT_STRIDE / 2)] = (unsigned short)(w[i] & 0xffffu); vt[(2 * i + 1) * (VT_STRIDE / 2)] = (unsigned short)(w[i] >> 16); }
 }
-DI void attn_wave(LAS unsigned char* lds, const GAS bf16_t* qptr  , GAS bf16_t* optr, float sink, int kt0, int nkt, bool mask_last_half, bool do_store, int lane) {
+DI void attn_wave(LAS unsigned char* lds, const bf16x8 (&qf)[4]  , GAS bf16_t* optr, float sink, int kt0, int nkt, bool mask_last_half, bool do_store, int lane) {
     const int r = lane & 31, h = lane >> 5;
-    bf16x8 qf[4];
-#pragma unroll
-    for (int ks = 0; ks < 4; ++ks) qf[ks] = *(const GAS bf16x8*)(qptr + 16 * ks + 8 * h);
     f32x16 st[6];
 #pragma unroll
     for (int kt = 0; kt < 6; ++kt) {
@@ -539,6 +555,40 @@
                 u32x2 w; w.x = pk2(ot[dt][4 * rg] * inv, ot[dt][4 * rg + 1] * inv); w.y = pk2(ot[dt][4 * rg + 2] * inv, ot[dt][4 * rg + 3] * inv);
                 *(GAS u32x2*)(optr + 32 * dt + 8 * rg + 4 * h) = w;
             }
+    }
+}
+struct AttnRegs { u32x4 k0[2], k1[2], v0[2], v1[2]; bf16x8 q[4]; };
+DI void attn_issue(const GAS bf16_t* Q, const GAS bf16_t* Kb, const GAS bf16_t* Vb, int it, int tid, int wid, int lane, AttnRegs& R) {
+    const int g = it & 1, n = (it >> 1) & 31, b = it >> 6;
+    const int kt0 = n >= 2 ? 0 : (2 - n) * 2, krow0 = b * SEQ + 64 * (n - 2);
+#pragma unroll
+    for (int i = 0; i < 2; ++i) {
+        const int pc = tid + 512 * i, row = 2 * (pc >> 3), ch = pc & 7;
+        if (pc < 768 && row >= 32 * kt0) {
+            const size_t go = (size_t)(krow0 + row) * 128 + 64 * g + 8 * ch;
+            R.k0[i] = *(const GAS u32x4*)(Kb + go); R.k1[i] = *(const GAS u32x4*)(Kb + go + 128);
+            R.v0[i] = *(const GAS u32x4*)(Vb + go); R.v1[i] = *(const GAS u32x4*)(Vb + go + 128);
+        }
+    }
+    const int hq = 4 * g + (wid >> 1), qrow = b * SEQ + 64 * n + 32 * (wid & 1) + (lane & 31);
+#pragma unroll
+    for (int ks = 0; ks < 4; ++ks) R.q[ks] = *(const GAS bf16x8*)(Q + (size_t)qrow * 512 + 64 * hq + 16 * ks + 8 * (lane >> 5));
+}
+DI void attn_commit(LAS unsigned char* lds, int it, int tid, const AttnRegs& R) {
+    const int n = (it >> 1) & 31, kt0 = n >= 2 ? 0 : (2 - n) * 2;
+#pragma unroll
+    for (int i = 0; i < 2; ++i) {
+        const int pc = tid + 512 * i, row = 2 * (pc >> 3), ch = pc & 7;
+        if (pc < 768 && row >= 32 * kt0) {
+            *(LAS u32x4*)(lds + row * KS_STRIDE + ch * 16) = R.k0[i]; *(LAS u32x4*)(lds + (row + 1) * KS_STRIDE + ch * 16) = R.k1[i];
+            const unsigned a[4] = {R.v0[i].x, R.v0[i].y, R.v0[i].z, R.v0[i].w}, c[4] = {R.v1[i].x, R.v1[i].y, R.v1[i].z, R.v1[i].w};
+            LAS unsigned char* vt = lds + VT_OFF + (8 * ch) * VT_STRIDE + row * 2;
+#pragma unroll
+            for (int j = 0; j < 4; ++j) {
+                *(LAS unsigned*)(vt + (2 * j) * VT_STRIDE) = (a[j] & 0xffffu) | (c[j] << 16);
+                *(LAS unsigned*)(vt + (2 * j + 1) * VT_STRIDE) = (a[j] >> 16) | (c[j] & 0xffff0000u);
+            }
+        }
     }
 }
 DI void attn_phase(const Params& p, LAS unsigned char* lds, int G, int kwid) {
@@ -548,54 +598,57 @@
     GAS bf16_t* MIX = (GAS bf16_t*)(ws + WS_MIX);
     const GAS float* sinks = (const GAS float*)p.in[10];
     constexpr int NPI = BATCH * 32 * 2, NSI = BATCH * 2;
-    for (int it = blockIdx.x; it < NPI + NSI; it += G) {
-        __syncthreads();
-        if (it < NPI) {
+    {
+        AttnRegs R;
+        int it = blockIdx.x;
+        if (it < NPI) attn_issue(Q, Kb, Vb, it, tid, wid, lane, R);
+        for (; it < NPI; it += G) {
+            __syncthreads();
+            attn_commit(lds, it, tid, R);
+            bf16x8 qf[4];
+#pragma unroll
+            for (int ks = 0; ks < 4; ++ks) qf[ks] = R.q[ks];
+            __syncthreads();
+            if (it + G < NPI) attn_issue(Q, Kb, Vb, it + G, tid, wid, lane, R);
             const int g = it & 1, n = (it >> 1) & 31, b = it >> 6;
             const int kt0 = n >= 2 ? 0 : (2 - n) * 2;
-            const int krow0 = b * SEQ + 64 * (n - 2);
-#pragma unroll
-            for (int i = 0; i < 3; ++i) {
-                const int cid = tid + 512 * i, row = cid >> 3, ch = cid & 7;
-                if (row >= 32 * kt0) {
-                    const size_t go = (size_t)(krow0 + row) * 128 + 64 * g + 8 * ch;
-                    attn_store_kv(lds, row, ch, *(const GAS u32x4*)(Kb + go), *(const GAS u32x4*)(Vb + go));
+            const int hq = 4 * g + (wid >> 1), qrow = b * SEQ + 64 * n + 32 * (wid & 1) + (lane & 31);
+            attn_wave(lds, qf, MIX + (size_t)qrow * 1024 + 64 * hq, sinks[hq], kt0, 6, false, true, lane);
+        }
+    }
+    for (int si = blockIdx.x; si < NSI; si += G) {
+        __syncthreads();
+        const int g = si & 1, b = si >> 1;
+        const GAS float* ck = (const GAS float*)p.in[2]; const GAS float* cv = (const GAS float*)p.in[3];
+#pragma unroll
+        for (int i = 0; i < 3; ++i) {
+            const int cid = tid + 512 * i, row = cid >> 3, ch = cid & 7;
+            if (row < 160) {
+                u32x4 kv = {0u, 0u, 0u, 0u}, vv = {0u, 0u, 0u, 0u};
+                if (row < 128) {
+                    const size_t go = ((size_t)(b * 128 + row) * 2 + g) * 64 + 8 * ch;
+                    kv = pk8(*(const GAS f32x4*)(ck + go), *(const GAS f32x4*)(ck + go + 4)); vv = pk8(*(const GAS f32x4*)(cv + go), *(const GAS f32x4*)(cv + go + 4));
+                } else if (row < 144) {
+                    const size_t go = (size_t)(MP + b * 16 + (row - 128)) * 128 + 64 * g + 8 * ch;
+                    kv = *(const GAS u32x4*)(Kb + go); vv = *(const GAS u32x4*)(Vb + go);
                 }
+                attn_store_kv(lds, row, ch, kv, vv);
             }
-            __syncthreads();
-            const int hq = 4 * g + (wid >> 1);
-            const int qrow = b * SEQ + 64 * n + 32 * (wid & 1) + (lane & 31);
-            attn_wave(lds, Q + (size_t)qrow * 512 + 64 * hq, MIX + (size_t)qrow * 1024 + 64 * hq, sinks[hq], kt0, 6, false, true, lane);
-        } else {
-            const int si = it - NPI, g = si & 1, b = si >> 1;
-            const GAS float* ck = (const GAS float*)p.in[2]; const GAS float* cv = (const GAS float*)p.in[3];
-#pragma unroll
-            for (int i = 0; i < 3; ++i) {
-                const int cid = tid + 512 * i, row = cid >> 3, ch = cid & 7;
-                if (row < 160) {
-                    u32x4 kv = {0u, 0u, 0u, 0u}, vv = {0u, 0u, 0u, 0u};
-                    if (row < 128) {
-                        const size_t go = ((size_t)(b * 128 + row) * 2 + g) * 64 + 8 * ch;
-                        kv = pk8(*(const GAS f32x4*)(ck + go), *(const GAS f32x4*)(ck + go + 4)); vv = pk8(*(const GAS f32x4*)(cv + go), *(const GAS f32x4*)(cv + go + 4));
-                    } else if (row < 144) {
-                        const size_t go = (size_t)(MP + b * 16 + (row - 128)) * 128 + 64 * g + 8 * ch;
-                        kv = *(const GAS u32x4*)(Kb + go); vv = *(const GAS u32x4*)(Vb + go);
-                    }
-                    attn_store_kv(lds, row, ch, kv, vv);
-                }
-            }
-            __syncthreads();
-            if (wid < 4) {
-                const int hq = 4 * g + wid;
-                const int qrow = MP + b * 16 + (lane & 15);
-                attn_wave(lds, Q + (size_t)qrow * 512 + 64 * hq, MIX + (size_t)qrow * 1024 + 64 * hq, sinks[hq], 0, 5, true, (lane & 31) < 16, lane);
-            }
+        }
+        __syncthreads();
+        if (wid < 4) {
+            const int hq = 4 * g + wid;
+            const int qrow = MP + b * 16 + (lane & 15);
+            bf16x8 qf[4];
+#pragma unroll
+            for (int ks = 0; ks < 4; ++ks) qf[ks] = *(const GAS bf16x8*)(Q + (size_t)qrow * 512 + 64 * hq + 16 * ks + 8 * (lane >> 5));
+            attn_wave(lds, qf, MIX + (size_t)qrow * 1024 + 64 * hq, sinks[hq], 0, 5, true, (lane & 31) < 16, lane);
         }
     }
     __syncthreads();
 }
 
-constexpr int NHELP = 6;
+constexpr int NHELP = 7;
 constexpr int SL_AQ = 0, AQ_STR = 136;
 constexpr int SL_GH = SL_AQ + 32 * AQ_STR, GH_STR = 48;
 constexpr int SL_VT = SL_GH + 32 * GH_STR, T_STR = 48;
@@ -603,7 +656,7 @@
 constexpr int SL_BT = SL_KT + 64 * T_STR, BT_STR = 40;
 constexpr int SL_WV = SL_BT + 64 * BT_STR;
 constexpr int SL_PB = SL_WV + 256;
-constexpr int SL_BON = SL_PB + 16 * 128 * 2;
+constexpr int SL_BON = SL_PB + 16 * 64 * 2;
 constexpr int SLOT_BYTES = SL_BON + 64;
 constexpr int RW_SLOTS = 0;
 constexpr int RW_LW2 = RW_SLOTS + NHELP * SLOT_BYTES;
@@ -617,7 +670,9 @@
 enum { CV_W0 = 0, CV_A0, CV_KK, CV_KA, CV_RK, CV_LG, CV_LB, CV_MR, CV_MK, CV_MV };
 #define MFMA16(a, b, c) __builtin_amdgcn_mfma_f32_16x16x32_bf16((a), (b), (c), 0, 0, 0)
 
-struct RwSeq { const GAS bf16_t* prw; const GAS bf16_t* act; const GAS float* shift0; const GAS float* wkv0; GAS float* wkv_out; GAS bf16_t* mix; int ntok; int h; };
+constexpr int RW_NC = SEQ / 16 + 1;
+struct RwSeq { const GAS bf16_t* prw_p; const GAS bf16_t* prw_s; const GAS bf16_t* act_p; const GAS bf16_t* act_s; GAS bf16_t* mix_p; GAS bf16_t* mix_s;
+               const GAS float* shift0; const GAS float* wkv0; GAS float* wkv_out_p; GAS float* wkv_out_s; int h; };
 
 DI void unpk8(u32x4 w, float (&o)[8]) { o[0] = bflo(w.x); o[1] = bfhi(w.x); o[2] = bflo(w.y); o[3] = bfhi(w.y); o[4] = bflo(w.z); o[5] = bfhi(w.z); o[6] = bflo(w.w); o[7] = bfhi(w.w); }
 DI unsigned dpp_shr1_u(unsigned x) { return (unsigned)__builtin_amdgcn_update_dpp(0, (int)x, 0x111, 0xf, 0xf, true); }
@@ -629,45 +684,92 @@
 DI void lora_act_pass(const Params& p, int G, int kwid) {
     const GAS bf16_t* PRW = (const GAS bf16_t*)(p.ws + WS_PRW); GAS bf16_t* ACTB = (GAS bf16_t*)(p.ws + WS_X1B);
     const GAS float* mu = (const GAS float*)p.in[11] + 1536; const GAS float* sh = (const GAS float*)p.in[5];
-    for (int i = blockIdx.x * 512 + kwid * 64 + lane_id(); i < MT * 36; i += G * 512) {
-        const int row = i / 36, pc = i - row * 36, d = pc * 8;
-        const bool samp = row >= MP; const int t = samp ? ((row - MP) & 15) : (row & 2047);
-        float c[8], pv[8], xs[8];
-        unpk8(*(const GAS u32x4*)(PRW + (size_t)row * RW_COLS + 1536 + d), c);
-        if (t > 0) unpk8(*(const GAS u32x4*)(PRW + (size_t)(row - 1) * RW_COLS + 1536 + d), pv);
-        else if (samp) { const GAS float* sp = sh + (size_t)((row - MP) >> 4) * RW_COLS + 1536 + d; const f32x4 a = *(const GAS f32x4*)sp, b = *(const GAS f32x4*)(sp + 4);
-#pragma unroll
-            for (int j = 0; j < 4; ++j) { pv[j] = a[j]; pv[4 + j] = b[j]; } }
-        else {
-#pragma unroll
-            for (int j = 0; j < 8; ++j) pv[j] = 0.f; }
+    for (int i = blockIdx.x * 512 + kwid * 64 + lane_id(); i < (MT / 4) * 36; i += G * 512) {
+        const int rb = i / 36, pc = i - rb * 36, d = pc * 8, row0 = rb * 4;
+        u32x4 raw[5];
+        const int rp = row0 > 0 ? row0 - 1 : 0;
+        raw[0] = *(const GAS u32x4*)(PRW + (size_t)rp * RW_COLS + 1536 + d);
+#pragma unroll
+        for (int r = 0; r < 4; ++r) raw[r + 1] = *(const GAS u32x4*)(PRW + (size_t)(row0 + r) * RW_COLS + 1536 + d);
         const f32x4 m0 = *(const GAS f32x4*)(mu + d), m1 = *(const GAS f32x4*)(mu + d + 4);
 #pragma unroll
-        for (int j = 0; j < 8; ++j) {
-            const float x = c[j] + (pv[j] - c[j]) * (j < 4 ? m0[j] : m1[j - 4]);
-            xs[j] = d < 64 ? 1.0f - 2.0f * __builtin_amdgcn_rcpf(__expf(2.0f * x) + 1.0f) : (d < 128 ? x : __builtin_amdgcn_rcpf(1.0f + __expf(-x)));
-        }
-        u32x4 w; w.x = pk2(xs[0], xs[1]); w.y = pk2(xs[2], xs[3]); w.z = pk2(xs[4], xs[5]); w.w = pk2(xs[6], xs[7]);
-        *(GAS u32x4*)(ACTB + (size_t)row * 288 + d) = w;
-    }
+        for (int r = 0; r < 4; ++r) {
+            const int row = row0 + r;
+            const bool samp = row >= MP; const int t = samp ? ((row - MP) & 15) : (row & 2047);
+            float c[8], pv[8], xs[8];
+            unpk8(raw[r + 1], c);
+            if (t > 0) unpk8(raw[r], pv);
+            else if (samp) { const GAS float* sp = sh + (size_t)((row - MP) >> 4) * RW_COLS + 1536 + d; const f32x4 a4 = *(const GAS f32x4*)sp, b4 = *(const GAS f32x4*)(sp + 4);
+#pragma unroll
+                for (int j = 0; j < 4; ++j) { pv[j] = a4[j]; pv[4 + j] = b4[j]; } }
+            else {
+#pragma unroll
+                for (int j = 0; j < 8; ++j) pv[j] = 0.f; }
+#pragma unroll
+            for (int j = 0; j < 8; ++j) {
+                const float x = c[j] + (pv[j] - c[j]) * (j < 4 ? m0[j] : m1[j - 4]);
+                xs[j] = d < 64 ? 1.0f - 2.0f * __builtin_amdgcn_rcpf(__expf(2.0f * x) + 1.0f) : (d < 128 ? x : __builtin_amdgcn_rcpf(1.0f + __expf(-x)));
+            }
+            u32x4 w; w.x = pk2(xs[0], xs[1]); w.y = pk2(xs[2], xs[3]); w.z = pk2(xs[4], xs[5]); w.w = pk2(xs[6], xs[7]);
+            *(GAS u32x4*)(ACTB + (size_t)row * 288 + d) = w;
+        }
+    }
+}
+DI void rw_post_chunk(LAS unsigned char* lds, const RwSeq& sq, int m, int hw, int lane_) {
+    int lane = lane_; asm volatile("" : "+v"(lane));
+    LAS unsigned char* sl = lds + RW_SLOTS + hw * SLOT_BYTES;
+    const bool sc = m == RW_NC - 1;
+    const int tk = lane >> 2, cq = lane & 3, c0 = 16 * cq, t = sc ? tk : 16 * m + tk;
+    const LAS float* yb = (const LAS float*)(sl + SL_AQ) + tk * 64 + c0;
+    const LAS float* CV = (const LAS float*)(lds + RW_CV);
+    f32x4 y[4]; float s = 0.f;
+#pragma unroll
+    for (int i = 0; i < 4; ++i) { y[i] = *(const LAS f32x4*)(yb + 4 * i); s += (y[i][0] + y[i][1]) + (y[i][2] + y[i][3]); }
+    const float mu = quad_sum(s) * (1.f / 64.f);
+    float qv = 0.f;
+#pragma unroll
+    for (int i = 0; i < 4; ++i) { y[i] = y[i] - mu; qv += (y[i][0] * y[i][0] + y[i][1] * y[i][1]) + (y[i][2] * y[i][2] + y[i][3] * y[i][3]); }
+    const float rs = __builtin_amdgcn_rsqf(quad_sum(qv) * (1.f / 64.f) + 64e-5f);
+    const float bon = *(const LAS float*)(sl + SL_BON + tk * 4);
+    float g[16], v[16];
+    { float t8[8]; const LAS bf16_t* pbp = (const LAS bf16_t*)(sl + SL_PB) + tk * 64 + c0;
+      unpk8(*(const LAS u32x4*)pbp, t8);
+#pragma unroll
+      for (int j = 0; j < 8; ++j) g[j] = t8[j];
+      unpk8(*(const LAS u32x4*)(pbp + 8), t8);
+#pragma unroll
+      for (int j = 0; j < 8; ++j) g[8 + j] = t8[j];
+#pragma unroll
+      for (int j = 0; j < 16; ++j) v[j] = bf2f(*(const LAS unsigned short*)(sl + SL_VT + (c0 + j) * T_STR + tk * 2)); }
+    f32x4 o[4];
+#pragma unroll
+    for (int i = 0; i < 4; ++i) {
+        const f32x4 lg = *(const LAS f32x4*)(CV + CV_LG * 64 + c0 + 4 * i), lb = *(const LAS f32x4*)(CV + CV_LB * 64 + c0 + 4 * i);
+#pragma unroll
+        for (int j = 0; j < 4; ++j) o[i][j] = ((y[i][j] * rs) * lg[j] + lb[j] + v[4 * i + j] * bon) * g[4 * i + j];
+    }
+    GAS bf16_t* op = (sc ? sq.mix_s : sq.mix_p) + (size_t)t * 1024 + 512 + 64 * sq.h + c0;
+    *(GAS u32x4*)op = pk8(o[0], o[1]); *(GAS u32x4*)(op + 8) = pk8(o[2], o[3]);
 }
 DI void rw_helper_chunk(LAS unsigned char* lds, const RwSeq& sq, int m, unsigned k, int hw, int ln_) {
     int ln = ln_; asm volatile("" : "+v"(ln));
-    const int tk = ln & 15, q = ln >> 4, t = 16 * m + tk;
+    const bool sc = m == RW_NC - 1;
+    const int tk = ln & 15, q = ln >> 4, t = sc ? tk : 16 * m + tk;
     LAS unsigned char* sl = lds + RW_SLOTS + hw * SLOT_BYTES;
     const LAS float* CV = (const LAS float*)(lds + RW_CV);
     volatile LAS unsigned* FLG = (volatile LAS unsigned*)(lds + RW_FLG);
-    const GAS bf16_t* prow = sq.prw + (size_t)t * RW_COLS;
+    const GAS bf16_t* prow = (sc ? sq.prw_s : sq.prw_p) + (size_t)t * RW_COLS;
     const bool tk0 = tk == 0;
+    if (k > 0) { flag_wait(FLG + 8 + hw, k); rw_post_chunk(lds, sq, m - NHELP, hw, ln); LDS_WAIT(); }
     const GAS bf16_t* pprev = prow - RW_COLS;
-    const bool gprev = tk0 && t > 0, sprev = tk0 && t == 0 && sq.shift0 != nullptr;
-    f32x4 aw[4], aa[4], ag[4];
+    const bool gprev = tk0 && t > 0, sprev = tk0 && sc;
     f32x4 rr[4], kx[4];
     u32x2 vvp[4];
     float ssq = 0.f;
+    bf16x8 f[9];
     {
-        bf16x8 f[9]; u32x2 rraw[3][4], rbnd[3][4];
-        const GAS bf16_t* arow = sq.act + (size_t)t * 288 + 8 * q;
+        u32x2 rraw[3][4], rbnd[3][4];
+        const GAS bf16_t* arow = (sc ? sq.act_s : sq.act_p) + (size_t)t * 288 + 8 * q;
 #pragma unroll
         for (int ks = 0; ks < 9; ++ks) f[ks] = *(const GAS bf16x8*)(arow + 32 * ks);
 #pragma unroll
@@ -679,19 +781,6 @@
                 if (gprev) rbnd[w][ct] = *(const GAS u32x2*)(pprev + col);
                 else if (sprev) { const f32x4 x = *(const GAS f32x4*)(sq.shift0 + col); u32x2 o; o.x = pk2(x[0], x[1]); o.y = pk2(x[2], x[3]); rbnd[w][ct] = o; }
             }
-#pragma unroll
-        for (int ct = 0; ct < 4; ++ct) {
-            const int wrow = 16 * ct + tk;
-            f32x4 x = {0.f, 0.f, 0.f, 0.f}, y = x, z = x;
-#pragma unroll
-            for (int ks = 0; ks < 2; ++ks) {
-                x = MFMA16(*(const LAS bf16x8*)(lds + RW_LW2 + wrow * 144 + (32 * ks + 8 * q) * 2), f[ks], x);
-                y = MFMA16(*(const LAS bf16x8*)(lds + RW_LA2 + wrow * 144 + (32 * ks + 8 * q) * 2), f[2 + ks], y);
-            }
-#pragma unroll
-            for (int ks = 0; ks < 5; ++ks) z = MFMA16(*(const LAS bf16x8*)(lds + RW_LG2 + wrow * 336 + (32 * ks + 8 * q) * 2), f[4 + ks], z);
-            aw[ct] = x; aa[ct] = y; ag[ct] = z;
-        }
 #pragma unroll
         for (int ct = 0; ct < 4; ++ct) {
             const int c = 16 * ct + 4 * q;
@@ -711,25 +800,35 @@
     }
     ssq += __shfl_xor(ssq, 16); ssq += __shfl_xor(ssq, 32);
     const float kinv = __builtin_amdgcn_rsqf(fmaxf(ssq, 1e-24f));
-    flag_wait(FLG + 16 + hw, k);
-    u32x2 fa2[4], fb2[4], fk2[4], fr2[4];
-    u32x2 Bbp[4], Kbp[4];
+    u32x2 fa2[2], fb2[2], fk2[2], fr2[2];
+    f32x4 Mab = {0.f, 0.f, 0.f, 0.f}, Mak = Mab, Mbr = Mab, Mkr = Mab;
+    u32x2 Kbp[4];
     float bon = 0.f;
 #pragma unroll
     for (int ct = 0; ct < 4; ++ct) {
         const int c = 16 * ct + 4 * q;
+        asm volatile("" ::: "memory");
+        f32x4 awc = {0.f, 0.f, 0.f, 0.f}, aac = awc, agc = awc;
+        { const int wrow = 16 * ct + tk;
+#pragma unroll
+          for (int ks = 0; ks < 2; ++ks) {
+              awc = MFMA16(*(const LAS bf16x8*)(lds + RW_LW2 + wrow * 144 + (32 * ks + 8 * q) * 2), f[ks], awc);
+              aac = MFMA16(*(const LAS bf16x8*)(lds + RW_LA2 + wrow * 144 + (32 * ks + 8 * q) * 2), f[2 + ks], aac);
+          }
+#pragma unroll
+          for (int ks = 0; ks < 5; ++ks) agc = MFMA16(*(const LAS bf16x8*)(lds + RW_LG2 + wrow * 336 + (32 * ks + 8 * q) * 2), f[4 + ks], agc); }
         const f32x4 w0 = *(const LAS f32x4*)(CV + CV_W0 * 64 + c), a0 = *(const LAS f32x4*)(CV + CV_A0 * 64 + c), kkc = *(const LAS f32x4*)(CV + CV_KK * 64 + c),
                     kac = *(const LAS f32x4*)(CV + CV_KA * 64 + c), rkc = *(const LAS f32x4*)(CV + CV_RK * 64 + c);
         f32x4 Bb, Kb, Wc, xa, xb, xk, xr;
 #pragma unroll
         for (int j = 0; j < 4; ++j) {
-            const float lw = -0.60653066f * __builtin_amdgcn_rcpf(1.0f + __expf(-(w0[j] + aw[ct][j])));
+            const float lw = -0.60653066f * __builtin_amdgcn_rcpf(1.0f + __expf(-(w0[j] + awc[j])));
             float cl = lw;
             cl += dpp_shr_f<0x111>(cl); cl += dpp_shr_f<0x112>(cl); cl += dpp_shr_f<0x114>(cl); cl += dpp_shr_f<0x118>(cl);
             const float E = __expf(cl), Einv = __builtin_amdgcn_rcpf(E);
             const float Ep = dpp_shr_f<0x111>(E), Em1 = tk0 ? 1.0f : Ep;
             const float WC = __shfl(E, (ln & 48) | 15);
-            const float sg = __builtin_amdgcn_rcpf(1.0f + __expf(-(a0[j] + aa[ct][j])));
+            const float sg = __builtin_amdgcn_rcpf(1.0f + __expf(-(a0[j] + aac[j])));
             const float kp = kx[ct][j] * (1.0f + (sg - 1.0f) * kac[j]);
             const float ah = kx[ct][j] * kkc[j] * kinv;
             const float bt = ah * sg * Einv, kt = kp * Einv;
@@ -737,28 +836,30 @@
             Bb[j] = bt * WC; Kb[j] = kt * WC; Wc[j] = WC;
             bon += rr[ct][j] * kp * rkc[j];
         }
-        { u32x2 o; o.x = pk2(xa[0], xa[1]); o.y = pk2(xa[2], xa[3]); fa2[ct] = o; o.x = pk2(xb[0], xb[1]); o.y = pk2(xb[2], xb[3]); fb2[ct] = o;
-          o.x = pk2(xk[0], xk[1]); o.y = pk2(xk[2], xk[3]); fk2[ct] = o; o.x = pk2(xr[0], xr[1]); o.y = pk2(xr[2], xr[3]); fr2[ct] = o;
-          o.x = pk2(Bb[0], Bb[1]); o.y = pk2(Bb[2], Bb[3]); Bbp[ct] = o; o.x = pk2(Kb[0], Kb[1]); o.y = pk2(Kb[2], Kb[3]); Kbp[ct] = o; }
+        { u32x2 o; o.x = pk2(xa[0], xa[1]); o.y = pk2(xa[2], xa[3]); fa2[ct & 1] = o; o.x = pk2(xb[0], xb[1]); o.y = pk2(xb[2], xb[3]); fb2[ct & 1] = o;
+          o.x = pk2(xk[0], xk[1]); o.y = pk2(xk[2], xk[3]); fk2[ct & 1] = o; o.x = pk2(xr[0], xr[1]); o.y = pk2(xr[2], xr[3]); fr2[ct & 1] = o;
+          o.x = pk2(Kb[0], Kb[1]); o.y = pk2(Kb[2], Kb[3]); Kbp[ct] = o;
+          const unsigned bw2[2] = {pk2(Bb[0], Bb[1]), pk2(Bb[2], Bb[3])};
+#pragma unroll
+          for (int j = 0; j < 4; ++j) *(LAS unsigned short*)(sl + SL_BT + (c + j) * BT_STR + tk * 2) = (unsigned short)(bw2[j >> 1] >> ((j & 1) * 16)); }
         if (tk0) *(LAS f32x4*)(sl + SL_WV + c * 4) = Wc;
-        { u32x2 gw; gw.x = pk2(ag[ct][0], ag[ct][1]); gw.y = pk2(ag[ct][2], ag[ct][3]);
-          *(LAS u32x2*)(sl + SL_PB + tk * 256 + c * 2) = gw; *(LAS u32x2*)(sl + SL_PB + tk * 256 + 128 + c * 2) = vvp[ct]; }
-        { const unsigned aw2[2] = {fa2[ct].x, fa2[ct].y}, rw2[2] = {fr2[ct].x, fr2[ct].y};
+        { u32x2 gw; gw.x = pk2(agc[0], agc[1]); gw.y = pk2(agc[2], agc[3]);
+          *(LAS u32x2*)(sl + SL_PB + tk * 128 + c * 2) = gw; }
+        { const unsigned aw2[2] = {fa2[ct & 1].x, fa2[ct & 1].y}, rw2[2] = {fr2[ct & 1].x, fr2[ct & 1].y};
 #pragma unroll
           for (int j = 0; j < 4; ++j) { const int sh = (j & 1) * 16;
               *(LAS unsigned short*)(sl + SL_VT + (c + j) * T_STR + tk * 2) = (unsigned short)(aw2[j >> 1] >> sh);
               *(LAS unsigned short*)(sl + SL_KT + (c + j) * T_STR + tk * 2) = (unsigned short)(rw2[j >> 1] >> sh); } }
+        if (ct & 1) {
+            u32x4 w_;
+#define RW_FR(P) (w_.x = P[0].x, w_.y = P[0].y, w_.z = P[1].x, w_.w = P[1].y, __builtin_bit_cast(bf16x8, w_))
+            const bf16x8 ga = RW_FR(fa2), gb = RW_FR(fb2), gk = RW_FR(fk2), gr = RW_FR(fr2);
+#undef RW_FR
+            Mab = MFMA16(gb, ga, Mab); Mak = MFMA16(gk, ga, Mak); Mbr = MFMA16(gb, gr, Mbr); Mkr = MFMA16(gk, gr, Mkr);
+        }
     }
     bon += __shfl_xor(bon, 16); bon += __shfl_xor(bon, 32);
     if (q == 0) *(LAS float*)(sl + SL_BON + tk * 4) = bon;
-    f32x4 Mab, Mak, Mbr, Mkr;
-    { u32x4 w_;
-#define RW_FR(P, KS) (w_.x = P[2 * (KS)].x, w_.y = P[2 * (KS)].y, w_.z = P[2 * (KS) + 1].x, w_.w = P[2 * (KS) + 1].y, __builtin_bit_cast(bf16x8, w_))
-      const bf16x8 fa0 = RW_FR(fa2, 0), fa1 = RW_FR(fa2, 1), fb0 = RW_FR(fb2, 0), fb1 = RW_FR(fb2, 1), fk0 = RW_FR(fk2, 0), fk1 = RW_FR(fk2, 1), fr0 = RW_FR(fr2, 0), fr1 = RW_FR(fr2, 1);
-#undef RW_FR
-      const f32x4 z = {0.f, 0.f, 0.f, 0.f};
-      Mab = MFMA16(fb1, fa1, MFMA16(fb0, fa0, z)); Mak = MFMA16(fk1, fa1, MFMA16(fk0, fa0, z));
-      Mbr = MFMA16(fb1, fr1, MFMA16(fb0, fr0, z)); Mkr = MFMA16(fk1, fr1, MFMA16(fk0, fr0, z)); }
 #pragma unroll
     for (int j = 0; j < 4; ++j) { const int s_ = 4 * q + j; if (s_ >= tk) { Mab[j] = 0.f; Mak[j] = 0.f; } if (s_ > tk) { Mbr[j] = 0.f; Mkr[j] = 0.f; } }
     LAS float* MabL = (LAS float*)(sl + SL_AQ); LAS float* MakL = MabL + 256; LAS float* MbrL = MabL + 512; LAS float* TNL = MabL + 768;
@@ -859,56 +960,16 @@
       o.x = pk2(Hq[0], Hq[1]); o.y = pk2(Hq[2], Hq[3]); *(LAS u32x2*)(sl + SL_GH + (16 + tk) * GH_STR + (4 * q) * 2) = o; }
 #pragma unroll
     for (int ct = 0; ct < 4; ++ct) {
-        const unsigned bw[2] = {Bbp[ct].x, Bbp[ct].y}, kw[2] = {Kbp[ct].x, Kbp[ct].y};
+        const unsigned kw[2] = {Kbp[ct].x, Kbp[ct].y};
         const unsigned vw[2] = {vvp[ct].x, vvp[ct].y};
 #pragma unroll
         for (int j = 0; j < 4; ++j) {
             const int c = 16 * ct + 4 * q + j; const int sh = (j & 1) * 16;
-            *(LAS unsigned short*)(sl + SL_BT + c * BT_STR + tk * 2) = (unsigned short)(bw[j >> 1] >> sh);
             *(LAS unsigned short*)(sl + SL_KT + c * T_STR + tk * 2) = (unsigned short)(kw[j >> 1] >> sh);
             *(LAS unsigned short*)(sl + SL_VT + c * T_STR + tk * 2) = (unsigned short)(vw[j >> 1] >> sh);
         }
     }
     flag_set(FLG + hw, k + 1, ln);
-}
-DI void rw_post_chunk(LAS unsigned char* lds, const RwSeq& sq, int m, int hw, int lane_) {
-    int lane = lane_; asm volatile("" : "+v"(lane));
-    LAS unsigned char* sl = lds + RW_SLOTS + hw * SLOT_BYTES;
-    const int tk = lane >> 2, cq = lane & 3, c0 = 16 * cq, t = 16 * m + tk;
-    const LAS float* yb = (const LAS float*)(sl + SL_AQ) + tk * 64 + c0;
-    const LAS float* CV = (const LAS float*)(lds + RW_CV);
-    f32x4 y[4]; float s = 0.f;
-#pragma unroll
-    for (int i = 0; i < 4; ++i) { y[i] = *(const LAS f32x4*)(yb + 4 * i); s += (y[i][0] + y[i][1]) + (y[i][2] + y[i][3]); }
-    const float mu = quad_sum(s) * (1.f / 64.f);
-    float qv = 0.f;
-#pragma unroll
-    for (int i = 0; i < 4; ++i) { y[i] = y[i] - mu; qv += (y[i][0] * y[i][0] + y[i][1] * y[i][1]) + (y[i][2] * y[i][2] + y[i][3] * y[i][3]); }
-    const float rs = __builtin_amdgcn_rsqf(quad_sum(qv) * (1.f / 64.f) + 64e-5f);
-    const float bon = *(const LAS float*)(sl + SL_BON + tk * 4);
-    const LAS bf16_t* pbp = (const LAS bf16_t*)(sl + SL_PB) + tk * 128 + c0;
-    float g[16], v[16];
-    { float t8[8]; unpk8(*(const LAS u32x4*)pbp, t8);
-#pragma unroll
-      for (int j = 0; j < 8; ++j) g[j] = t8[j];
-      unpk8(*(const LAS u32x4*)(pbp + 8), t8);
-#pragma unroll
-      for (int j = 0; j < 8; ++j) g[8 + j] = t8[j];
-      unpk8(*(const LAS u32x4*)(pbp + 64), t8);
-#pragma unroll
-      for (int j = 0; j < 8; ++j) v[j] = t8[j];
-      unpk8(*(const LAS u32x4*)(pbp + 72), t8);
-#pragma unroll
-      for (int j = 0; j < 8; ++j) v[8 + j] = t8[j]; }
-    f32x4 o[4];
-#pragma unroll
-    for (int i = 0; i < 4; ++i) {
-        const f32x4 lg = *(const LAS f32x4*)(CV + CV_LG * 64 + c0 + 4 * i), lb = *(const LAS f32x4*)(CV + CV_LB * 64 + c0 + 4 * i);
-#pragma unroll
-        for (int j = 0; j < 4; ++j) o[i][j] = ((y[i][j] * rs) * lg[j] + lb[j] + v[4 * i + j] * bon) * g[4 * i + j];
-    }
-    GAS bf16_t* op = sq.mix + (size_t)t * 1024 + 512 + 64 * sq.h + c0;
-    *(GAS u32x4*)op = pk8(o[0], o[1]); *(GAS u32x4*)(op + 8) = pk8(o[2], o[3]);
 }
 DI bf16x8 pack_acc8(const f32x16& x, int s2) {
     u32x4 w;
@@ -920,19 +981,17 @@
     const int wid = kwid;
     unsigned char* ws = p.ws;
     volatile LAS unsigned* FLG = (volatile LAS unsigned*)(lds + RW_FLG);
-    for (int it = blockIdx.x; it < 2 * BATCH * 8; it += G) {
-        const bool samp = it >= BATCH * 8;
-        const int bh = samp ? it - BATCH * 8 : it, b = bh >> 3, h = bh & 7;
+    for (int bh = blockIdx.x; bh < BATCH * 8; bh += G) {
+        const int b = bh >> 3, h = bh & 7;
         RwSeq sq;
-        const int row0 = samp ? MP + b * DEC_SEQ : b * SEQ;
-        sq.prw = (const GAS bf16_t*)(ws + WS_PRW) + (size_t)row0 * RW_COLS;
-        sq.mix = (GAS bf16_t*)(ws + WS_MIX) + (size_t)row0 * 1024;
-        sq.act = (const GAS bf16_t*)(ws + WS_X1B) + (size_t)row0 * 288;
-        sq.shift0 = samp ? (const GAS float*)p.in[5] + (size_t)b * RW_COLS : nullptr;
-        sq.wkv0 = samp ? (const GAS float*)p.in[4] + (size_t)bh * 4096 : nullptr;
-        sq.wkv_out = (GAS float*)p.out + (samp ? O_SW : O_PW) + (size_t)bh * 4096;
-        sq.ntok = samp ? DEC_SEQ : SEQ; sq.h = h;
-        const int NC = sq.ntok / 16;
+        sq.prw_p = (const GAS bf16_t*)(ws + WS_PRW) + (size_t)(b * SEQ) * RW_COLS; sq.prw_s = (const GAS bf16_t*)(ws + WS_PRW) + (size_t)(MP + b * DEC_SEQ) * RW_COLS;
+        sq.act_p = (const GAS bf16_t*)(ws + WS_X1B) + (size_t)(b * SEQ) * 288; sq.act_s = (const GAS bf16_t*)(ws + WS_X1B) + (size_t)(MP + b * DEC_SEQ) * 288;
+        sq.mix_p = (GAS bf16_t*)(ws + WS_MIX) + (size_t)(b * SEQ) * 1024; sq.mix_s = (GAS bf16_t*)(ws + WS_MIX) + (size_t)(MP + b * DEC_SEQ) * 1024;
+        sq.shift0 = (const GAS float*)p.in[5] + (size_t)b * RW_COLS;
+        sq.wkv0 = (const GAS float*)p.in[4] + (size_t)bh * 4096;
+        sq.wkv_out_p = (GAS float*)p.out + O_PW + (size_t)bh * 4096; sq.wkv_out_s = (GAS float*)p.out + O_SW + (size_t)bh * 4096;
+        sq.h = h;
+        constexpr int NC = RW_NC;
         __syncthreads();
         int td = wid * 64 + lane_id(); asm volatile("" : "+v"(td));
         { const GAS bf16_t* W2T = (const GAS bf16_t*)(ws + WS_W2T) + (size_t)(64 * h) * 64; const GAS bf16_t* A2T = (const GAS bf16_t*)(ws + WS_A2T) + (size_t)(64 * h) * 64;
@@ -951,8 +1010,7 @@
               const GAS float* mu = (const GAS float*)p.in[11];
               CV[CV_MR * 64 + td] = mu[c]; CV[CV_MK * 64 + td] = mu[512 + c]; CV[CV_MV * 64 + td] = mu[1024 + c];
           }
-          if (td >= 64 && td < 64 + 288) ((LAS float*)(lds + RW_MUL))[td - 64] = ((const GAS float*)p.in[11])[1536 + td - 64];
-          if (td >= 384 && td < 384 + 24) FLG[td - 384] = 0u;
+          if (td >= 384 && td < 384 + 16) FLG[td - 384] = 0u;
         }
         __syncthreads();
         if (wid == 0) {
@@ -965,14 +1023,23 @@
 #pragma unroll
                 for (int nt = 0; nt < 2; ++nt)
 #pragma unroll
-                    for (int g4 = 0; g4 < 4; ++g4) {
-                        f32x4 x = {0.f, 0.f, 0.f, 0.f};
-                        if (sq.wkv0) x = *(const GAS f32x4*)(sq.wkv0 + (size_t)(32 * nt + r) * 64 + 32 * jt + 8 * g4 + 4 * hh);
-                        St[jt][nt][4 * g4] = x[0]; St[jt][nt][4 * g4 + 1] = x[1]; St[jt][nt][4 * g4 + 2] = x[2]; St[jt][nt][4 * g4 + 3] = x[3];
-                    }
+                    for (int i = 0; i < 16; ++i) St[jt][nt][i] = 0.f;
             for (int m = 0; m < NC; ++m) {
                 const int hw = m % NHELP; const unsigned k = (unsigned)(m / NHELP);
                 LAS unsigned char* sl = lds + RW_SLOTS + hw * SLOT_BYTES;
+                if (m == NC - 1) {
+#pragma unroll
+                    for (int jt = 0; jt < 2; ++jt)
+#pragma unroll
+                        for (int nt = 0; nt < 2; ++nt)
+#pragma unroll
+                            for (int g4 = 0; g4 < 4; ++g4) {
+                                const size_t o_ = (size_t)(32 * nt + r) * 64 + 32 * jt + 8 * g4 + 4 * hh;
+                                *(GAS f32x4*)(sq.wkv_out_p + o_) = (f32x4){St[jt][nt][4 * g4], St[jt][nt][4 * g4 + 1], St[jt][nt][4 * g4 + 2], St[jt][nt][4 * g4 + 3]};
+                                const f32x4 x = *(const GAS f32x4*)(sq.wkv0 + o_);
+                                St[jt][nt][4 * g4] = x[0]; St[jt][nt][4 * g4 + 1] = x[1]; St[jt][nt][4 * g4 + 2] = x[2]; St[jt][nt][4 * g4 + 3] = x[3];
+                            }
+                }
                 flag_wait(FLG + hw, k + 1);
                 f32x16 P1[2];
 #pragma unroll
@@ -1026,21 +1093,14 @@
                 for (int nt = 0; nt < 2; ++nt)
 #pragma unroll
                     for (int g4 = 0; g4 < 4; ++g4)
-                        *(GAS f32x4*)(sq.wkv_out + (size_t)(32 * nt + r) * 64 + 32 * jt + 8 * g4 + 4 * hh) = (f32x4){St[jt][nt][4 * g4], St[jt][nt][4 * g4 + 1], St[jt][nt][4 * g4 + 2], St[jt][nt][4 * g4 + 3]};
+                        *(GAS f32x4*)(sq.wkv_out_s + (size_t)(32 * nt + r) * 64 + 32 * jt + 8 * g4 + 4 * hh) = (f32x4){St[jt][nt][4 * g4], St[jt][nt][4 * g4 + 1], St[jt][nt][4 * g4 + 2], St[jt][nt][4 * g4 + 3]};
             __builtin_amdgcn_s_setprio(0);
-        } else if (wid != 4) {
-            int ln = lane_id(); asm volatile("" : "+v"(ln));
-            const int hw = wid < 4 ? wid - 1 : wid - 2;
-            unsigned k = 0;
-            for (int m = hw; m < NC; m += NHELP, ++k) rw_helper_chunk(lds, sq, m, k, hw, ln);
         } else {
             int ln = lane_id(); asm volatile("" : "+v"(ln));
-            for (int m = 0; m < NC; ++m) {
-                const int hw = m % NHELP; const unsigned k = (unsigned)(m / NHELP);
-                flag_wait(FLG + 8 + hw, k + 1);
-                rw_post_chunk(lds, sq, m, hw, ln);
-                flag_set(FLG + 16 + hw, k + 1, ln);
-            }
+            const int hw = wid - 1;
+            unsigned k = 0; int mlast = -1;
+            for (int m = hw; m < NC; m += NHELP, ++k) { rw_helper_chunk(lds, sq, m, k, hw, ln); mlast = m; }
+            if (mlast >= 0) { flag_wait(FLG + 8 + hw, k); rw_post_chunk(lds, sq, mlast, hw, ln); }
         }
     }
     __syncthreads();
@@ -1118,7 +1178,7 @@
 DI void finish_out(const Params& p, int G, int kwid) {
     const int lane = lane_id(), gw = blockIdx.x * 8 + kwid, NGW = G * 8;
     const GAS float* slab = (const GAS float*)(p.ws + WS_SLAB); const GAS float* xs = (const GAS float*)p.in[1];
-    GAS float* out = (GAS float*)p.out; GAS bf16_t* X1B = (GAS bf16_t*)(p.ws + WS_X1B); GAS float* SSQ = (GAS float*)(p.ws + WS_SSQ);
+    GAS float* out = (GAS float*)p.out; GAS bf16_t* X1B = (GAS bf16_t*)(p.ws + WS_X1B); const GAS float* SSQ = (const GAS float*)(p.ws + WS_SSQ); GAS float* SS1 = (GAS float*)(p.ws + WS_SS1);
     for (int r = gw; r < MS; r += NGW) {
         float ss = 0.f;
 #pragma unroll
@@ -1132,7 +1192,12 @@
             ss += (v[0] * v[0] + v[1] * v[1]) + (v[2] * v[2] + v[3] * v[3]);
         }
         ss = wave_sum(ss);
-        if (lane < 16) SSQ[(size_t)(MP + r) * 16 + lane] = lane == 0 ? ss : 0.f;
+        if (lane == 0) SS1[MP + r] = ss;
+    }
+    for (int r = blockIdx.x * 512 + kwid * 64 + lane; r < MP; r += G * 512) {
+        const GAS f32x4* sp = (const GAS f32x4*)(SSQ + (size_t)r * 16);
+        const f32x4 t4 = (sp[0] + sp[1]) + (sp[2] + sp[3]);
+        SS1[r] = (t4[0] + t4[1]) + (t4[2] + t4[3]);
     }
 }
 DI void finish_down(const Params& p, int G, int kwid) {
@@ -1178,7 +1243,7 @@
     SEAM(3);
     if (IN(4)) {
         pg8::Gemm g{(const bf16_t*)(ws + WS_X1B), (const bf16_t*)(ws + WS_WUP), MT, D_FF, 1024}; pg8::StaticOrder S; S.init(MT, D_FF, 1024, G, (int)blockIdx.x);
-        EpiUp E{(const GAS float*)(ws + WS_SSQ), (GAS bf16_t*)(ws + WS_U)};
+        EpiUp E{(const GAS float*)(ws + WS_SS1), (GAS bf16_t*)(ws + WS_U)};
         pg8::gemm_phase<EpiUp, pg8::StaticOrder>(lds, g, S, E, kwid);
     }
     SEAM(4);
```

Result: faster. 1.913 ms (-5.4%).
